# Optimization experiments

Hardware: AMD Instinct MI355X
Metric: run time of the kernel (lower is better)

The kernel has to match this reference:

```python
"""One layer of a hybrid decoder trunk with parallel head groups (Hymba-style integration).

Inputs:  x (BATCH, SEQ, D_MODEL) float32 residual stream, mem (BATCH, MEM_LEN, D_MODEL) float32
         memory tokens, plus per-layer parameters (leading DEPTH axis) and one shared T5
         relative-bias table.
Output:  (BATCH, SEQ, D_MODEL).

Layer:  h = RMSNorm_pre(x); one combined input projection of h is partitioned into
  * dilated sliding-window attention heads (LongNet mixture of (window, dilation) =
    (128,1),(512,4),(2048,16); keys gathered by stride, causal; the three pattern outputs
    of each head are combined weighted by their softmax denominators; T5 bias on logits)
  * GLA heads (chunked gated linear attention, low-rank data-dependent decay)
  * memory cross-attention heads (4 heads into 256 memory tokens)
  * a SiLU gate path of the full mixing width (Mamba-block style widening)
concatenated over head groups, gated, projected once, post-RMSNorm, added to residual.
"""
import math
import jax, jax.numpy as jnp
from jax import lax
import numpy as np

D_MODEL = 2048
BATCH = 2
SEQ = 4096
DEPTH = 1

HEAD_DIM = 64
N_HEADS_DIL = 12
DIL_PATTERNS = ((128, 1), (512, 4), (2048, 16))
DIL_BLOCK = 128
N_HEADS_GLA = 4
GLA_DK = 128
GLA_DV = 256
GLA_GATE_RANK = 16
GLA_TAU = 16.0
GLA_CHUNK = 64
N_HEADS_MEM = 4
MEM_LEN = 256
REL_BUCKETS = 32
REL_MAX_DIST = 2048
EPS = 1e-6
NEG_INF = -1e30

D_DIL = N_HEADS_DIL * HEAD_DIM
D_GLA_K = N_HEADS_GLA * GLA_DK
D_GLA_V = N_HEADS_GLA * GLA_DV
D_MEM = N_HEADS_MEM * HEAD_DIM
D_MIX = D_DIL + D_GLA_V + D_MEM
IN_SIZES = (D_DIL, D_DIL, D_DIL,
            D_GLA_K, D_GLA_K, D_GLA_V,
            GLA_GATE_RANK,
            D_MEM,
            D_MIX)
D_IN_PROJ = sum(IN_SIZES)
IN_SPLIT_IDX = tuple(int(i) for i in np.cumsum(IN_SIZES)[:-1])


def rmsnorm(x, w):
    xf = x.astype(jnp.float32)
    y = xf * lax.rsqrt(jnp.mean(xf * xf, axis=-1, keepdims=True) + EPS)
    return (y * w.astype(jnp.float32)).astype(x.dtype)


def t5_bucket(dist):
    """Causal T5 bucketing of non-negative distances into REL_BUCKETS log-spaced buckets."""
    max_exact = REL_BUCKETS // 2
    n = jnp.maximum(dist, 1).astype(jnp.float32)
    large = max_exact + (jnp.log(n / max_exact) / math.log(REL_MAX_DIST / max_exact)
                         * (REL_BUCKETS - max_exact)).astype(jnp.int32)
    large = jnp.minimum(large, REL_BUCKETS - 1)
    return jnp.where(dist < max_exact, dist, large)


def dilated_attention(q, k, v, rel_bias):
    """q,k,v: (B,S,H,Dh), q pre-scaled. rel_bias: (REL_BUCKETS, H). Returns (B,S,H,Dh)."""
    B, S, H, Dh = q.shape
    BLK = DIL_BLOCK
    i = jnp.arange(BLK)[:, None]
    m = jnp.arange(2 * BLK)[None, :]
    rel = i - m + BLK
    outs, lses = [], []
    for window, dil in DIL_PATTERNS:
        back = window // dil
        assert back <= BLK
        L = S // dil
        nb = -(-L // BLK)
        Lp = nb * BLK

        def to_sub(t):
            return t.reshape(B, L, dil, H, Dh).transpose(0, 2, 3, 1, 4)

        qs, ks, vs = to_sub(q), to_sub(k), to_sub(v)
        qb = jnp.pad(qs, ((0, 0),) * 3 + ((0, Lp - L), (0, 0))).reshape(B, dil, H, nb, BLK, Dh)

        def band(t):
            tp = jnp.pad(t, ((0, 0),) * 3 + ((BLK, Lp - L), (0, 0)))
            prev = tp[..., :Lp, :].reshape(B, dil, H, nb, BLK, Dh)
            cur = tp[..., BLK:, :].reshape(B, dil, H, nb, BLK, Dh)
            return jnp.concatenate([prev, cur], axis=-2)

        kb, vb = band(ks), band(vs)
        key_idx = jnp.arange(nb)[:, None, None] * BLK - BLK + m[None]
        mask = (rel >= 0)[None] & (rel <= back)[None] & (key_idx >= 0)
        bias = rel_bias.astype(jnp.float32)[t5_bucket(jnp.clip(rel, 0, back) * dil)]
        bias = bias.transpose(2, 0, 1)
        logits = jnp.einsum('bghnqc,bghnkc->bghnqk', qb.astype(jnp.float32), kb.astype(jnp.float32))
        logits = logits + bias[None, None, :, None]
        logits = jnp.where(mask[None, None, None], logits, NEG_INF)
        mx = jnp.max(logits, axis=-1, keepdims=True)
        p = jnp.exp(logits - mx)
        den = jnp.sum(p, axis=-1, keepdims=True)
        o = jnp.einsum('bghnqk,bghnkc->bghnqc', p, vb.astype(jnp.float32)) / den
        lse = (mx + jnp.log(den))[..., 0]
        o = o.reshape(B, dil, H, Lp, Dh)[..., :L, :].transpose(0, 3, 1, 2, 4).reshape(B, S, H, Dh)
        lse = lse.reshape(B, dil, H, Lp)[..., :L].transpose(0, 3, 1, 2).reshape(B, S, H)
        outs.append(o)
        lses.append(lse)
    w = jax.nn.softmax(jnp.stack(lses, axis=0), axis=0)
    out = jnp.sum(w[..., None] * jnp.stack(outs, axis=0), axis=0)
    return out.astype(q.dtype)


def gla_attention(q, k, v, log_alpha, norm_w):
    """Chunked gated linear attention. q,k,log_alpha: (B,S,H,dk), v: (B,S,H,dv)."""
    B, S, H, dk = q.shape
    dv = v.shape[-1]
    C = GLA_CHUNK
    N = S // C
    f32 = lambda t: t.astype(jnp.float32).reshape(B, N, C, H, t.shape[-1])
    qc, kc, vc, la = f32(q), f32(k), f32(v), f32(log_alpha)
    b = jnp.cumsum(la, axis=2)
    b_last = b[:, :, -1:]
    q_t = qc * jnp.exp(b)
    k_t = kc * jnp.exp(-b)
    k_s = kc * jnp.exp(b_last - b)
    causal = jnp.tril(jnp.ones((C, C), dtype=bool))
    A = jnp.einsum('bnqhc,bnkhc->bnhqk', q_t, k_t)
    A = jnp.where(causal, A, 0.0)
    o_intra = jnp.einsum('bnhqk,bnkhv->bnqhv', A, vc)
    kv = jnp.einsum('bnkhc,bnkhv->bnhcv', k_s, vc)
    decay = jnp.exp(b_last[:, :, 0])

    def step(state, inp):
        dec, kv_n = inp
        return dec[..., None] * state + kv_n, state

    _, states = lax.scan(step, jnp.zeros((B, H, dk, dv), jnp.float32),
                         (jnp.moveaxis(decay, 1, 0), jnp.moveaxis(kv, 1, 0)))
    states = jnp.moveaxis(states, 0, 1)
    o_inter = jnp.einsum('bnqhc,bnhcv->bnqhv', q_t, states)
    o = (o_intra + o_inter).reshape(B, S, H, dv)
    return rmsnorm(o, norm_w).astype(q.dtype)


def memory_attention(q, mem_n, w_mem_kv):
    """q: (B,S,Hm,Dh) pre-scaled; mem_n: (B,M,D). Returns (B,S,Hm,Dh)."""
    B, M, _ = mem_n.shape
    kv = mem_n @ w_mem_kv
    mk, mv = jnp.split(kv, 2, axis=-1)
    mk = mk.reshape(B, M, N_HEADS_MEM, HEAD_DIM)
    mv = mv.reshape(B, M, N_HEADS_MEM, HEAD_DIM)
    logits = jnp.einsum('bshc,bmhc->bhsm', q.astype(jnp.float32), mk.astype(jnp.float32))
    p = jax.nn.softmax(logits, axis=-1)
    return jnp.einsum('bhsm,bmhc->bshc', p, mv.astype(jnp.float32)).astype(q.dtype)


def setup_inputs(seed: int = 0) -> dict:
    key = jax.random.key(seed)
    ks = jax.random.split(key, 12)
    nrm = lambda k, shape, s: jax.random.normal(k, shape, jnp.float32) * s
    return {
        "x": nrm(ks[0], (BATCH, SEQ, D_MODEL), 1.0),
        "mem": nrm(ks[1], (BATCH, MEM_LEN, D_MODEL), 1.0),
        "norm_pre_w": 1.0 + nrm(ks[2], (DEPTH, D_MODEL), 0.02),
        "w_in": nrm(ks[3], (DEPTH, D_MODEL, D_IN_PROJ), D_MODEL ** -0.5),
        "rel_bias": nrm(ks[4], (REL_BUCKETS, N_HEADS_DIL), 0.1),
        "w_gla_gate2": nrm(ks[5], (DEPTH, GLA_GATE_RANK, D_GLA_K), GLA_GATE_RANK ** -0.5),
        "b_gla_gate": nrm(ks[6], (DEPTH, D_GLA_K), 0.1),
        "gla_norm_w": 1.0 + nrm(ks[7], (DEPTH, GLA_DV), 0.02),
        "mem_norm_w": 1.0 + nrm(ks[8], (DEPTH, D_MODEL), 0.02),
        "w_mem_kv": nrm(ks[9], (DEPTH, D_MODEL, 2 * D_MEM), D_MODEL ** -0.5),
        "w_out": nrm(ks[10], (DEPTH, D_MIX, D_MODEL), D_MIX ** -0.5),
        "norm_post_w": 1.0 + nrm(ks[11], (DEPTH, D_MODEL), 0.02),
    }


def reference(x, mem, norm_pre_w, w_in, rel_bias, w_gla_gate2, b_gla_gate, gla_norm_w,
              mem_norm_w, w_mem_kv, w_out, norm_post_w):
    B, S, _ = x.shape
    for l in range(DEPTH):
        h = rmsnorm(x, norm_pre_w[l])
        proj = h @ w_in[l]
        dq, dk, dv, gq, gk, gv, g_lr, mq, gate = jnp.split(proj, IN_SPLIT_IDX, axis=-1)
        a = dilated_attention(dq.reshape(B, S, N_HEADS_DIL, HEAD_DIM) * (HEAD_DIM ** -0.5),
                              dk.reshape(B, S, N_HEADS_DIL, HEAD_DIM),
                              dv.reshape(B, S, N_HEADS_DIL, HEAD_DIM), rel_bias)
        log_alpha = jax.nn.log_sigmoid((g_lr @ w_gla_gate2[l] + b_gla_gate[l]).astype(jnp.float32)) / GLA_TAU
        o_gla = gla_attention(gq.reshape(B, S, N_HEADS_GLA, GLA_DK) * (GLA_DK ** -0.5),
                              gk.reshape(B, S, N_HEADS_GLA, GLA_DK),
                              gv.reshape(B, S, N_HEADS_GLA, GLA_DV),
                              log_alpha.reshape(B, S, N_HEADS_GLA, GLA_DK), gla_norm_w[l])
        o_mem = memory_attention(mq.reshape(B, S, N_HEADS_MEM, HEAD_DIM) * (HEAD_DIM ** -0.5),
                                 rmsnorm(mem, mem_norm_w[l]), w_mem_kv[l])
        mix = jnp.concatenate([a.reshape(B, S, D_DIL), o_gla.reshape(B, S, D_GLA_V),
                               o_mem.reshape(B, S, D_MEM)], axis=-1)
        y = (mix * jax.nn.silu(gate)) @ w_out[l]
        x = x + rmsnorm(y, norm_post_w[l])
    return x
```

## Files before the change

### kernel.hip

```cpp
#include <hip/hip_runtime.h>
#include <cstdint>
#include <cstdio>
#include <cmath>

constexpr int BATCH = 2, SEQ = 4096, DM = 2048, M = BATCH * SEQ;
constexpr int NH_DIL = 12, HD = 64, D_DIL = 768;
constexpr int NH_GLA = 4, GDK = 128, GDV = 256, GRANK = 16, D_GK = 512, D_GV = 1024;
constexpr int NH_MEM = 4, MEML = 256, D_MEM = 256;
constexpr int D_MIX = 2048, NPROJ = 6672;
constexpr int C_DQ = 0, C_DK = 768, C_DV = 1536, C_GQ = 2304, C_GK = 2816, C_GV = 3328, C_LR = 4352, C_MQ = 4368, C_GATE = 4624;
constexpr float EPS = 1e-6f;

typedef unsigned short bf16_t;
__device__ __forceinline__ unsigned f2bf(float f) { unsigned u = __builtin_bit_cast(unsigned, f); return (u + 0x7fffu + ((u >> 16) & 1u)) >> 16; }
__device__ __forceinline__ float bf2f(unsigned short h) { return __builtin_bit_cast(float, ((unsigned)h) << 16); }
__device__ __forceinline__ float bfround(float f) { return bf2f((unsigned short)f2bf(f)); }

constexpr size_t MiB = 1u << 20;
constexpr size_t WS_CTL = 0;
constexpr size_t WS_RSTDX = 1 * MiB, WS_RSTDM = 1 * MiB + 64 * 1024, WS_BIAS = 1 * MiB + 128 * 1024, WS_DEC = 1 * MiB + 512 * 1024;
constexpr size_t WS_GLR = 2 * MiB, WS_MK = 2 * MiB + 512 * 1024, WS_MV = 2 * MiB + 768 * 1024, WS_LSE = 3 * MiB, WS_MEMB = 5 * MiB;
constexpr size_t WS_WOUT = 8 * MiB, WS_WMEM = 16 * MiB, WS_WIN = 18 * MiB, WS_XB = 45 * MiB;
constexpr size_t WS_DQ = 77 * MiB, WS_DK = 89 * MiB, WS_DV = 101 * MiB, WS_OP = 113 * MiB;
constexpr size_t WS_GQ = 149 * MiB, WS_GK = 157 * MiB, WS_GV = 165 * MiB, WS_MQ = 181 * MiB, WS_SG = 185 * MiB, WS_MIXG = 217 * MiB;
constexpr size_t WS_KV = 18 * MiB, WS_SN = 50 * MiB, WS_Y = 82 * MiB;

__global__ void k_prep_rows(const float* __restrict__ x, bf16_t* __restrict__ xb, float* __restrict__ rstd, int nrows) {
    const int wave = (blockIdx.x * blockDim.x + threadIdx.x) >> 6, lane = threadIdx.x & 63;
    if (wave >= nrows) return;
    const float* xr = x + (size_t)wave * DM;
    float s = 0.f;
    for (int i = lane; i < DM; i += 64) { float v = xr[i]; s += v * v; xb[(size_t)wave * DM + i] = (bf16_t)f2bf(v); }
    for (int o = 32; o > 0; o >>= 1) s += __shfl_xor(s, o);
    if (lane == 0) rstd[wave] = 1.0f / sqrtf(s / DM + EPS);
}

__global__ void __launch_bounds__(256) k_gemm_naive(const bf16_t* __restrict__ A, const float* __restrict__ B, const float* __restrict__ kw,
                                                    const float* __restrict__ rs, int Mr, int N, int K, int mode, unsigned char* ws) {
    __shared__ float As[16][64 + 1];
    __shared__ float Bs[16][64 + 1];
    const int tx = threadIdx.x & 15, ty = threadIdx.x >> 4;
    const int m0 = blockIdx.y * 64, n0 = blockIdx.x * 64;
    float acc[4][4] = {};
    for (int k0 = 0; k0 < K; k0 += 16) {
        for (int i = threadIdx.x; i < 64 * 16; i += 256) {
            const int r = i >> 4, kk = i & 15;
            As[kk][r] = bf2f(A[(size_t)(m0 + r) * K + k0 + kk]);
        }
        for (int i = threadIdx.x; i < 64 * 16; i += 256) {
            const int kk = i >> 6, c = i & 63;
            const int n = n0 + c;
            float v = 0.f;
            if (n < N) { v = B[(size_t)(k0 + kk) * N + n]; if (kw) v *= kw[k0 + kk]; v = bfround(v); }
            Bs[kk][c] = v;
        }
        __syncthreads();
#pragma unroll
        for (int kk = 0; kk < 16; ++kk) {
            float a[4], b[4];
#pragma unroll
            for (int i = 0; i < 4; ++i) { a[i] = As[kk][ty * 4 + i]; b[i] = Bs[kk][tx * 4 + i]; }
#pragma unroll
            for (int i = 0; i < 4; ++i)
#pragma unroll
                for (int j = 0; j < 4; ++j) acc[i][j] += a[i] * b[j];
        }
        __syncthreads();
    }
    for (int i = 0; i < 4; ++i) {
        const int m = m0 + ty * 4 + i;
        const float r = rs ? rs[m] : 1.f;
        for (int j = 0; j < 4; ++j) {
            const int n = n0 + tx * 4 + j;
            if (n >= N) continue;
            const float v = acc[i][j] * r;
            if (mode == 0) {
                if (n < C_DK) ((bf16_t*)(ws + WS_DQ))[(size_t)m * 768 + n] = (bf16_t)f2bf(v * 0.125f);
                else if (n < C_DV) ((bf16_t*)(ws + WS_DK))[(size_t)m * 768 + (n - C_DK)] = (bf16_t)f2bf(v);
                else if (n < C_GQ) ((bf16_t*)(ws + WS_DV))[(size_t)m * 768 + (n - C_DV)] = (bf16_t)f2bf(v);
                else if (n < C_GK) ((bf16_t*)(ws + WS_GQ))[(size_t)m * 512 + (n - C_GQ)] = (bf16_t)f2bf(v * 0.08838834764831845f);
                else if (n < C_GV) ((bf16_t*)(ws + WS_GK))[(size_t)m * 512 + (n - C_GK)] = (bf16_t)f2bf(v);
                else if (n < C_LR) ((bf16_t*)(ws + WS_GV))[(size_t)m * 1024 + (n - C_GV)] = (bf16_t)f2bf(v);
                else if (n < C_MQ) ((float*)(ws + WS_GLR))[(size_t)m * 16 + (n - C_LR)] = v;
                else if (n < C_GATE) ((bf16_t*)(ws + WS_MQ))[(size_t)m * 256 + (n - C_MQ)] = (bf16_t)f2bf(v * 0.125f);
                else ((bf16_t*)(ws + WS_SG))[(size_t)m * 2048 + (n - C_GATE)] = (bf16_t)f2bf(v / (1.f + __expf(-v)));
            } else if (mode == 1) {
                if (n < 256) ((bf16_t*)(ws + WS_MK))[(size_t)m * 256 + n] = (bf16_t)f2bf(v);
                else ((bf16_t*)(ws + WS_MV))[(size_t)m * 256 + (n - 256)] = (bf16_t)f2bf(v);
            } else {
                ((float*)(ws + WS_Y))[(size_t)m * N + n] = v;
            }
        }
    }
}

__device__ __forceinline__ int t5_bucket(int dist) {
    if (dist < 16) return dist;
    const double v = log((double)dist / 16.0) / log(128.0) * 16.0;
    int large = 16 + (int)v;
    return large < 31 ? large : 31;
}

__global__ void k_bias_table(const float* __restrict__ rel_bias, float* __restrict__ T) {
    const int i = blockIdx.x * blockDim.x + threadIdx.x;
    if (i >= 3 * 12 * 132) return;
    const int rel = i % 132, h = (i / 132) % 12, p = i / (132 * 12);
    const int dil = p == 0 ? 1 : (p == 1 ? 4 : 16);
    float v = 0.f;
    if (rel <= 128) v = rel_bias[t5_bucket(rel * dil) * 12 + h];
    T[i] = v;
}

__global__ void __launch_bounds__(256) k_dil_attn_naive(const bf16_t* __restrict__ DQ, const bf16_t* __restrict__ DK, const bf16_t* __restrict__ DV, const float* __restrict__ T,
                                 bf16_t* __restrict__ OP, float* __restrict__ LSE) {
    const int i = blockIdx.x * blockDim.x + threadIdx.x;
    if (i >= M * 12 * 3) return;
    const int h = i % 12, m = (i / 12) % M, p = i / (12 * M);
    const int b = m / SEQ, t = m % SEQ;
    const int dil = p == 0 ? 1 : (p == 1 ? 4 : 16);
    float q[64];
    for (int d = 0; d < 64; ++d) q[d] = bf2f(DQ[(size_t)m * 768 + h * 64 + d]);
    float mx = -1e30f, l = 0.f, o[64];
    for (int d = 0; d < 64; ++d) o[d] = 0.f;
    for (int rel = 0; rel <= 128; ++rel) {
        const int tk = t - rel * dil;
        if (tk < 0) break;
        const size_t km = (size_t)(b * SEQ + tk);
        float s = 0.f;
        for (int d = 0; d < 64; ++d) s += q[d] * bf2f(DK[km * 768 + h * 64 + d]);
        s += T[(p * 12 + h) * 132 + rel];
        const float mn = fmaxf(mx, s), a = __expf(mx - mn), pe = __expf(s - mn);
        l = l * a + pe;
        for (int d = 0; d < 64; ++d) o[d] = o[d] * a + pe * bf2f(DV[km * 768 + h * 64 + d]);
        mx = mn;
    }
    const float inv = 1.f / l;
    for (int d = 0; d < 64; ++d) OP[(size_t)p * M * 768 + (size_t)m * 768 + h * 64 + d] = (bf16_t)f2bf(o[d] * inv);
    LSE[((size_t)p * M + m) * 12 + h] = mx + __logf(l);
}

__global__ void k_dil_combine(const bf16_t* __restrict__ OP, const float* __restrict__ LSE, const bf16_t* __restrict__ SG, bf16_t* __restrict__ MIXG) {
    const int i = blockIdx.x * blockDim.x + threadIdx.x;
    if (i >= M * 768) return;
    const int c = i % 768, m = i / 768, h = c / 64;
    float l0 = LSE[((size_t)0 * M + m) * 12 + h], l1 = LSE[((size_t)1 * M + m) * 12 + h], l2 = LSE[((size_t)2 * M + m) * 12 + h];
    const float mx = fmaxf(l0, fmaxf(l1, l2));
    const float w0 = __expf(l0 - mx), w1 = __expf(l1 - mx), w2 = __expf(l2 - mx);
    const float o = (w0 * bf2f(OP[(size_t)m * 768 + c]) + w1 * bf2f(OP[(size_t)M * 768 + (size_t)m * 768 + c]) + w2 * bf2f(OP[(size_t)2 * M * 768 + (size_t)m * 768 + c])) / (w0 + w1 + w2);
    MIXG[(size_t)m * 2048 + c] = (bf16_t)f2bf(o * bf2f(SG[(size_t)m * 2048 + c]));
}

__global__ void __launch_bounds__(256) k_mem_attn_naive(const bf16_t* __restrict__ MQ, const bf16_t* __restrict__ MK, const bf16_t* __restrict__ MV, const bf16_t* __restrict__ SG, bf16_t* __restrict__ MIXG) {
    const int i = blockIdx.x * blockDim.x + threadIdx.x;
    if (i >= M * 4) return;
    const int h = i % 4, m = i / 4, b = m / SEQ;
    float q[64];
    for (int d = 0; d < 64; ++d) q[d] = bf2f(MQ[(size_t)m * 256 + h * 64 + d]);
    float mx = -1e30f, l = 0.f, o[64];
    for (int d = 0; d < 64; ++d) o[d] = 0.f;
    for (int j = 0; j < MEML; ++j) {
        const size_t km = (size_t)(b * MEML + j);
        float s = 0.f;
        for (int d = 0; d < 64; ++d) s += q[d] * bf2f(MK[km * 256 + h * 64 + d]);
        const float mn = fmaxf(mx, s), a = __expf(mx - mn), pe = __expf(s - mn);
        l = l * a + pe;
        for (int d = 0; d < 64; ++d) o[d] = o[d] * a + pe * bf2f(MV[km * 256 + h * 64 + d]);
        mx = mn;
    }
    const float inv = 1.f / l;
    for (int d = 0; d < 64; ++d) { const int c = 1792 + h * 64 + d; MIXG[(size_t)m * 2048 + c] = (bf16_t)f2bf(o[d] * inv * bf2f(SG[(size_t)m * 2048 + c])); }
}

__global__ void __launch_bounds__(256) k_gla_naive(const bf16_t* __restrict__ GQ, const bf16_t* __restrict__ GK, const bf16_t* __restrict__ GV, const float* __restrict__ GLR,
                                                   const float* __restrict__ w2, const float* __restrict__ bg, const float* __restrict__ gnw, const bf16_t* __restrict__ SG, bf16_t* __restrict__ MIXG) {
    __shared__ float sq[128], sk[128], sa[128], red[4];
    const int b = blockIdx.x / 4, h = blockIdx.x % 4, v = threadIdx.x;
    float S[128];
#pragma unroll
    for (int c = 0; c < 128; ++c) S[c] = 0.f;
    float wcol[16]; float bgc = 0.f;
    if (v < 128) { for (int j = 0; j < 16; ++j) wcol[j] = w2[j * 512 + h * 128 + v]; bgc = bg[h * 128 + v]; }
    const float gw = gnw[v];
    for (int t = 0; t < SEQ; ++t) {
        const size_t m = (size_t)b * SEQ + t;
        if (v < 128) {
            float z = bgc;
            for (int j = 0; j < 16; ++j) z += GLR[m * 16 + j] * wcol[j];
            const float ls = fminf(z, 0.f) - log1pf(__expf(-fabsf(z)));
            sa[v] = __expf(ls * (1.f / 16.f));
            sq[v] = bf2f(GQ[m * 512 + h * 128 + v]);
            sk[v] = bf2f(GK[m * 512 + h * 128 + v]);
        }
        __syncthreads();
        const float vv = bf2f(GV[m * 1024 + h * 256 + v]);
        float o = 0.f;
#pragma unroll
        for (int c = 0; c < 128; ++c) { S[c] = sa[c] * S[c] + sk[c] * vv; o += sq[c] * S[c]; }
        float s2 = o * o;
        for (int of = 32; of > 0; of >>= 1) s2 += __shfl_xor(s2, of);
        if ((v & 63) == 0) red[v >> 6] = s2;
        __syncthreads();
        const float tot = red[0] + red[1] + red[2] + red[3];
        const float r = 1.f / sqrtf(tot / 256.f + EPS);
        const int c = 768 + h * 256 + v;
        MIXG[m * 2048 + c] = (bf16_t)f2bf(o * r * gw * bf2f(SG[m * 2048 + c]));
    }
}

__global__ void k_final(const float* __restrict__ x, const float* __restrict__ Y, const float* __restrict__ w, float* __restrict__ out) {
    const int wave = (blockIdx.x * blockDim.x + threadIdx.x) >> 6, lane = threadIdx.x & 63;
    if (wave >= M) return;
    const float* yr = Y + (size_t)wave * DM;
    float s = 0.f;
    for (int i = lane; i < DM; i += 64) { float v = yr[i]; s += v * v; }
    for (int o = 32; o > 0; o >>= 1) s += __shfl_xor(s, o);
    const float r = 1.0f / sqrtf(s / DM + EPS);
    for (int i = lane; i < DM; i += 64) out[(size_t)wave * DM + i] = x[(size_t)wave * DM + i] + yr[i] * r * w[i];
}

namespace pg8 {
#define PG8_LAS __attribute__((address_space(3)))
typedef unsigned short bf16_t;
typedef short bf16x8 __attribute__((ext_vector_type(8)));
typedef float f32x4 __attribute__((ext_vector_type(4)));
typedef unsigned u32x4 __attribute__((ext_vector_type(4)));
constexpr int BM = 256, BK = 64, HALF = 128, HTB = HALF * BK * 2  , STAGE_BYTES = 8 * HTB, NXCD = 8, WGM = 8;

__host__ __device__ __forceinline__ int lds_byte(int r, int c) { const int st = (r >> 4) * 2 + (c >> 5), rr = r & 15, cc = c & 31, ob = rr * 64 + cc * 2; return st * 1024 + (ob ^ (((ob >> 9) & 1) << 5)); }
__host__ __device__ __forceinline__ void stage_rc(int b, int& R, int& C) { const int st = b / 1024, sb = b % 1024, swz = sb ^ (((sb >> 9) & 1) << 5); R = (st >> 1) * 16 + swz / 64; C = (st & 1) * 32 + (swz % 64) / 2; }
__host__ __device__ __forceinline__ int perm32(int rho) { const int n = rho >> 4, i = rho & 15; return 8 * (i >> 2) + 4 * n + (i & 3); }

struct Unit { int pm, pn; };
struct Gemm { const bf16_t* A; const bf16_t* Bt; int M, N, K; };

struct StaticOrder {
    int nM, nN, nwg, G, c;
    __host__ __device__ void init(int M, int N, int G_, int c_) { nM = M / BM; nN = N / BM; nwg = nM * nN; G = G_; c = c_; }
    __host__ __device__ bool next(int i, Unit& u) const {
        const long L = (long)i * G + c; if (L >= nwg) return false;
        int wgid = (int)L; { const int q = nwg / NXCD, r = nwg % NXCD, xcd = wgid % NXCD, off = wgid / NXCD; wgid = (xcd < r ? xcd * (q + 1) : r * (q + 1) + (xcd - r) * q) + off; }
        const int nig = WGM * nN, gid = wgid / nig, fm = gid * WGM, gsz = (nM - fm) < WGM ? (nM - fm) : WGM;
        u.pm = fm + ((wgid % nig) % gsz); u.pn = (wgid % nig) / gsz; return true;
    }
    __device__ __forceinline__ void a_ready(const Unit&) const {}
    __device__ __forceinline__ void done(const Unit&) const {}
};


__device__ __forceinline__ unsigned cvt_pk_bf16(float lo, float hi) { unsigned r; asm volatile("v_cvt_pk_bf16_f32 %0, %1, %2" : "=v"(r) : "v"(lo), "v"(hi)); return r; }

struct EpiProj {
    static constexpr bool PERM = true, AFTER_DRAIN = false;
    unsigned char* ws; const float* rstd;
    __device__ __forceinline__ void operator()(const f32x4 (&acc)[2][2][4][2], const Unit& u, int wr, int wc, int fr, int fq) const {
        const int row0 = u.pm * BM + wr * 64 + fr; const int t = u.pn;
        bf16_t* base; int ldc, coff; float sc = 1.f; int act = 0;
        if (t < 3)       { base = (bf16_t*)(ws + WS_DQ); ldc = 768;  coff = t * 256;        sc = 0.125f; }
        else if (t < 6)  { base = (bf16_t*)(ws + WS_DK); ldc = 768;  coff = (t - 3) * 256; }
        else if (t < 9)  { base = (bf16_t*)(ws + WS_DV); ldc = 768;  coff = (t - 6) * 256; }
        else if (t < 11) { base = (bf16_t*)(ws + WS_GQ); ldc = 512;  coff = (t - 9) * 256;  sc = 0.08838834764831845f; }
        else if (t < 13) { base = (bf16_t*)(ws + WS_GK); ldc = 512;  coff = (t - 11) * 256; }
        else if (t < 17) { base = (bf16_t*)(ws + WS_GV); ldc = 1024; coff = (t - 13) * 256; }
        else if (t == 17){ base = (bf16_t*)(ws + WS_MQ); ldc = 256;  coff = 0;              sc = 0.125f; }
        else if (t < 26) { base = (bf16_t*)(ws + WS_SG); ldc = 2048; coff = (t - 18) * 256; act = 1; }
        else             { base = nullptr; ldc = 16; coff = 0; act = 2; }
        if (act == 2) {
            if (wc == 0 && fq < 2) {
                float* G = (float*)(ws + WS_GLR);
#pragma unroll
                for (int ai = 0; ai < 2; ++ai)
#pragma unroll
                    for (int m = 0; m < 4; ++m) { const int r = row0 + ai * HALF + m * 16; const float rs = rstd[r];
                        *(f32x4*)(G + (size_t)r * 16 + 8 * fq) = acc[ai][0][m][0] * rs; *(f32x4*)(G + (size_t)r * 16 + 8 * fq + 4) = acc[ai][0][m][1] * rs; }
            }
            return;
        }
        const int col0 = coff + wc * 32 + 8 * fq;
#pragma unroll
        for (int ai = 0; ai < 2; ++ai)
#pragma unroll
            for (int m = 0; m < 4; ++m) { const int r = row0 + ai * HALF + m * 16; const float rs = rstd[r] * sc; bf16_t* rowp = base + (size_t)r * ldc + col0;
#pragma unroll
                for (int bj = 0; bj < 2; ++bj) { f32x4 v0 = acc[ai][bj][m][0] * rs, v1 = acc[ai][bj][m][1] * rs;
                    if (act == 1) {
#pragma unroll
                        for (int i = 0; i < 4; ++i) { v0[i] = v0[i] * __builtin_amdgcn_rcpf(1.f + __expf(-v0[i])); v1[i] = v1[i] * __builtin_amdgcn_rcpf(1.f + __expf(-v1[i])); }
                    }
                    u32x4 w; w.x = cvt_pk_bf16(v0[0], v0[1]); w.y = cvt_pk_bf16(v0[2], v0[3]); w.z = cvt_pk_bf16(v1[0], v1[1]); w.w = cvt_pk_bf16(v1[2], v1[3]);
                    *(u32x4*)(rowp + bj * HALF) = w; } }
    }
};
struct EpiMemKV {
    static constexpr bool PERM = true, AFTER_DRAIN = false;
    unsigned char* ws; const float* rstd;
    __device__ __forceinline__ void operator()(const f32x4 (&acc)[2][2][4][2], const Unit& u, int wr, int wc, int fr, int fq) const {
        const int row0 = u.pm * BM + wr * 64 + fr;
        bf16_t* base = (bf16_t*)(ws + (u.pn == 0 ? WS_MK : WS_MV));
        const int col0 = wc * 32 + 8 * fq;
#pragma unroll
        for (int ai = 0; ai < 2; ++ai)
#pragma unroll
            for (int m = 0; m < 4; ++m) { const int r = row0 + ai * HALF + m * 16; const float rs = rstd[r]; bf16_t* rowp = base + (size_t)r * 256 + col0;
#pragma unroll
                for (int bj = 0; bj < 2; ++bj) { const f32x4 v0 = acc[ai][bj][m][0] * rs, v1 = acc[ai][bj][m][1] * rs;
                    u32x4 w; w.x = cvt_pk_bf16(v0[0], v0[1]); w.y = cvt_pk_bf16(v0[2], v0[3]); w.z = cvt_pk_bf16(v1[0], v1[1]); w.w = cvt_pk_bf16(v1[2], v1[3]);
                    *(u32x4*)(rowp + bj * HALF) = w; } }
    }
};
struct EpiF32 {
    static constexpr bool PERM = false, AFTER_DRAIN = false;
    float* O; int ldc;
    __device__ __forceinline__ void operator()(const f32x4 (&acc)[2][2][4][2], const Unit& u, int wr, int wc, int fr, int fq) const {
        const int row0 = u.pm * BM + wr * 64 + fr, col0 = u.pn * BM + wc * 32 + 4 * fq;
#pragma unroll
        for (int ai = 0; ai < 2; ++ai)
#pragma unroll
            for (int m = 0; m < 4; ++m) { float* rowp = O + (size_t)(row0 + ai * HALF + m * 16) * ldc + col0;
#pragma unroll
                for (int bj = 0; bj < 2; ++bj)
#pragma unroll
                    for (int n = 0; n < 2; ++n) *(f32x4*)(rowp + bj * HALF + n * 16) = acc[ai][bj][m][n]; }
    }
};

template <class Epi, class Sched, bool ALIGN_EPI = false, bool SP2 = false>
__device__ __forceinline__ void gemm_phase(PG8_LAS unsigned char* lds, const Gemm g, const Sched& S, const Epi& E) {
    const int tid = threadIdx.x, wid = __builtin_amdgcn_readfirstlane(tid >> 6), lane = tid & 63, wr = wid >> 2, wc = wid & 3, fr = lane & 15, fq = lane >> 4;
    const int K = g.K, nt = K / BK;
    unsigned voffA[2], voffB[2];
#pragma unroll
    for (int i = 0; i < 2; ++i) { int R, C; stage_rc(tid * 16 + i * 8192, R, C); const int Rb = Epi::PERM ? ((R & ~31) + perm32(R & 31)) : R;
        voffA[i] = (unsigned)(R * K + C) * 2u; voffB[i] = (unsigned)(Rb * K + C) * 2u; }
    const size_t kstep = (size_t)(BK * 2);
    const size_t hstep = (size_t)HALF * K * 2;
    const size_t tstep = 2 * hstep;
    const unsigned ldsw = (unsigned)wid * 1024u;
    const int aoff = lds_byte(wr * 64 + fr, fq * 8), boff = lds_byte(wc * 32 + fr, fq * 8);
#define PG8_SA(b, h) (((b) * 2 + (h)) * HTB)
#define PG8_SB(b, h) ((4 + (b) * 2 + (h)) * HTB)
#define PG8_STAGE(bufoff, gbase, voff) do { _Pragma("unroll") for (int _i = 0; _i < 2; ++_i) \
        __builtin_amdgcn_global_load_lds((const unsigned*)((const char*)(gbase) + (voff)[_i]), (PG8_LAS unsigned*)(lds + (bufoff) + ldsw + _i * 8192), 16, 0, 0); } while (0)
#define PG8_LDA(dst, b, h) do { _Pragma("unroll") for (int m = 0; m < 4; ++m) _Pragma("unroll") for (int k = 0; k < 2; ++k) dst[m][k] = *(const PG8_LAS bf16x8*)(lds + PG8_SA(b, h) + aoff + m * 2048 + k * 1024); } while (0)
#define PG8_LDB(dst, b, h) do { _Pragma("unroll") for (int n = 0; n < 2; ++n) _Pragma("unroll") for (int k = 0; k < 2; ++k) dst[n][k] = *(const PG8_LAS bf16x8*)(lds + PG8_SB(b, h) + boff + n * 2048 + k * 1024); } while (0)
#define PG8_MMA(ai, bj, At, Bt) do { __builtin_amdgcn_s_setprio(1); _Pragma("unroll") for (int m = 0; m < 4; ++m) _Pragma("unroll") for (int n = 0; n < 2; ++n) _Pragma("unroll") for (int k = 0; k < 2; ++k) \
        acc[ai][bj][m][n] = __builtin_amdgcn_mfma_f32_16x16x32_bf16(Bt[n][k], At[m][k], acc[ai][bj][m][n], 0, 0, 0); __builtin_amdgcn_s_setprio(0); } while (0)
#define PG8_WAIT_V(n) asm volatile("s_waitcnt vmcnt(" #n ")" ::: "memory")
#define PG8_WAIT_L(n) asm volatile("s_waitcnt lgkmcnt(" #n ")" ::: "memory")
#define PG8_BAR __builtin_amdgcn_s_barrier()
#define PG8_SCHED __builtin_amdgcn_sched_barrier(0)
    Unit cur, nxt; int ui = 0;
    if (!S.next(0, cur)) return;
    f32x4 acc[2][2][4][2];
#pragma unroll
    for (int a = 0; a < 2; ++a)
#pragma unroll
        for (int b = 0; b < 2; ++b)
#pragma unroll
            for (int m = 0; m < 4; ++m)
#pragma unroll
                for (int n = 0; n < 2; ++n) acc[a][b][m][n] = (f32x4){0.f, 0.f, 0.f, 0.f};
    bf16x8 At[4][2], B0[2][2], B1[2][2];
    const char* cA = (const char*)g.A + (size_t)cur.pm * tstep; const char* cB = (const char*)g.Bt + (size_t)cur.pn * tstep;
    S.a_ready(cur);
    if constexpr (SP2) {
        PG8_STAGE(PG8_SB(0, 0), cB, voffB); PG8_STAGE(PG8_SB(0, 1), cB + hstep, voffB); PG8_STAGE(PG8_SA(0, 0), cA, voffA); PG8_STAGE(PG8_SA(0, 1), cA + hstep, voffA);
        if (wr == 1) PG8_BAR;
        PG8_WAIT_V(2); PG8_BAR;
        PG8_STAGE(PG8_SB(1, 0), cB + kstep, voffB); PG8_STAGE(PG8_SA(1, 0), cA + kstep, voffA); PG8_STAGE(PG8_SB(1, 1), cB + hstep + kstep, voffB);
        PG8_WAIT_V(6); PG8_BAR;
    } else {
        PG8_STAGE(PG8_SB(0, 0), cB, voffB); PG8_STAGE(PG8_SA(0, 0), cA, voffA); PG8_STAGE(PG8_SB(0, 1), cB + hstep, voffB); PG8_STAGE(PG8_SA(0, 1), cA + hstep, voffA);
        if (wr == 1) PG8_BAR;
        PG8_WAIT_V(4); PG8_BAR;
        PG8_STAGE(PG8_SB(1, 0), cB + kstep, voffB); PG8_STAGE(PG8_SA(1, 0), cA + kstep, voffA); PG8_STAGE(PG8_SB(1, 1), cB + hstep + kstep, voffB);
        PG8_WAIT_V(6); PG8_BAR;
    }
    for (;;) {
        const bool has_next = S.next(ui + 1, nxt);
        const char* nA = has_next ? (const char*)g.A + (size_t)nxt.pm * tstep : cA; const char* nB = has_next ? (const char*)g.Bt + (size_t)nxt.pn * tstep : cB;
        for (int t = 0; t < nt; t += 2) {
            const bool last = (t == nt - 2);
            const char* a1 = cA + (size_t)(t + 1) * kstep;
            const char* a2 = last ? nA : cA + (size_t)(t + 2) * kstep; const char* b2 = last ? nB : cB + (size_t)(t + 2) * kstep;
            const char* a3 = a2 + kstep; const char* b3 = b2 + kstep;
            if (last && has_next) S.a_ready(nxt);
            if constexpr (SP2) {
            PG8_LDB(B0, 0, 0); PG8_LDB(B1, 0, 1); PG8_SCHED; PG8_LDA(At, 0, 0); PG8_STAGE(PG8_SA(1, 1), a1 + hstep, voffA);
            PG8_WAIT_V(8); PG8_WAIT_L(0); PG8_BAR; PG8_MMA(0, 0, At, B0); PG8_MMA(0, 1, At, B1); PG8_BAR; PG8_SCHED;
            PG8_LDA(At, 0, 1); PG8_STAGE(PG8_SB(0, 0), b2, voffB); PG8_STAGE(PG8_SB(0, 1), b2 + hstep, voffB); PG8_STAGE(PG8_SA(0, 0), a2, voffA);
            PG8_WAIT_V(8); PG8_WAIT_L(0); PG8_BAR; PG8_MMA(1, 0, At, B0); PG8_MMA(1, 1, At, B1); PG8_BAR; PG8_SCHED;
            PG8_LDB(B0, 1, 0); PG8_LDB(B1, 1, 1); PG8_SCHED; PG8_LDA(At, 1, 0); PG8_STAGE(PG8_SA(0, 1), a2 + hstep, voffA);
            PG8_WAIT_V(8); PG8_WAIT_L(0); PG8_BAR; PG8_MMA(0, 0, At, B0); PG8_MMA(0, 1, At, B1); PG8_BAR; PG8_SCHED;
            PG8_LDA(At, 1, 1); PG8_STAGE(PG8_SB(1, 0), b3, voffB); PG8_STAGE(PG8_SB(1, 1), b3 + hstep, voffB); PG8_STAGE(PG8_SA(1, 0), a3, voffA);
            PG8_WAIT_V(8); PG8_WAIT_L(0); PG8_BAR; PG8_MMA(1, 0, At, B0); PG8_MMA(1, 1, At, B1); PG8_BAR; PG8_SCHED;
            } else {
            PG8_LDB(B0, 0, 0); PG8_SCHED; PG8_LDA(At, 0, 0); PG8_STAGE(PG8_SA(1, 1), a1 + hstep, voffA);
            PG8_WAIT_L(8); PG8_BAR; PG8_WAIT_L(0); PG8_MMA(0, 0, At, B0); PG8_BAR; PG8_SCHED;
            PG8_LDB(B1, 0, 1); PG8_STAGE(PG8_SB(0, 0), b2, voffB);
            PG8_BAR; PG8_WAIT_L(0); PG8_MMA(0, 1, At, B1); PG8_BAR;
            PG8_LDA(At, 0, 1); PG8_STAGE(PG8_SA(0, 0), a2, voffA);
            PG8_BAR; PG8_WAIT_L(0); PG8_MMA(1, 0, At, B0); PG8_BAR; PG8_SCHED;
            PG8_STAGE(PG8_SB(0, 1), b2 + hstep, voffB);
            PG8_WAIT_V(6); PG8_BAR; PG8_MMA(1, 1, At, B1); PG8_BAR;
            PG8_LDB(B0, 1, 0); PG8_SCHED; PG8_LDA(At, 1, 0); PG8_STAGE(PG8_SA(0, 1), a2 + hstep, voffA);
            PG8_WAIT_L(8); PG8_BAR; PG8_WAIT_L(0); PG8_MMA(0, 0, At, B0); PG8_BAR; PG8_SCHED;
            PG8_LDB(B1, 1, 1); PG8_STAGE(PG8_SB(1, 0), b3, voffB);
            PG8_BAR; PG8_WAIT_L(0); PG8_MMA(0, 1, At, B1); PG8_BAR;
            PG8_LDA(At, 1, 1); PG8_STAGE(PG8_SA(1, 0), a3, voffA);
            PG8_BAR; PG8_WAIT_L(0); PG8_MMA(1, 0, At, B0); PG8_BAR; PG8_SCHED;
            PG8_STAGE(PG8_SB(1, 1), b3 + hstep, voffB);
            PG8_WAIT_V(6); PG8_BAR; PG8_MMA(1, 1, At, B1); PG8_BAR;
            }
        }
        if constexpr (ALIGN_EPI) { if (wr == 0) PG8_BAR; }
        if constexpr (!Epi::AFTER_DRAIN) { E(acc, cur, wr, wc, fr, fq); S.done(cur); }
        if (!has_next) break;
#pragma unroll
        for (int a = 0; a < 2; ++a)
#pragma unroll
            for (int b = 0; b < 2; ++b)
#pragma unroll
                for (int m = 0; m < 4; ++m)
#pragma unroll
                    for (int n = 0; n < 2; ++n) acc[a][b][m][n] = (f32x4){0.f, 0.f, 0.f, 0.f};
        cur = nxt; cA = nA; cB = nB; ++ui;
        if constexpr (ALIGN_EPI) { if (wr == 1) PG8_BAR; }
    }
    PG8_WAIT_V(0);
    if constexpr (!ALIGN_EPI) { if (wr == 0) PG8_BAR; }
    PG8_BAR;
    if constexpr (Epi::AFTER_DRAIN) { E.fused(acc, cur, wr, wc, fr, fq, lds, wid, lane); S.done(cur); }
#undef PG8_SA
#undef PG8_SB
#undef PG8_STAGE
#undef PG8_LDA
#undef PG8_LDB
#undef PG8_MMA
#undef PG8_WAIT_V
#undef PG8_WAIT_L
#undef PG8_BAR
#undef PG8_SCHED
}
}

#ifndef PG8_SP2
#define PG8_SP2 true
#endif
#ifndef PG8_ALIGN
#define PG8_ALIGN true
#endif

#define GAS __attribute__((address_space(1)))
#define LAS __attribute__((address_space(3)))
typedef unsigned v4u __attribute__((ext_vector_type(4)));
typedef float f32x4 __attribute__((ext_vector_type(4)));
typedef short bf16x8 __attribute__((ext_vector_type(8)));
typedef GAS unsigned gu32;
typedef GAS unsigned long long gu64;
#define RLX_AGENT __ATOMIC_RELAXED, __HIP_MEMORY_SCOPE_AGENT
#define LDS_WAIT() asm volatile("s_waitcnt lgkmcnt(0)" ::: "memory")
#define VM_WAIT() asm volatile("s_waitcnt vmcnt(0)" ::: "memory")

#define XB_TMO      128
#define XB_XCNT(j)  (256  + 64 * (j))
#define XB_XSUB(j)  (1280 + 64 * (j))
#define XB_XGEN(j)  (2304 + 64 * (j))
#define XB_TOP      3328
#define XB_TOPGEN   3392
#define XCD_BAR_WORDS 3456
#define XB_SPIN_CAP (1u << 18)

__device__ __forceinline__ unsigned xb_ld(unsigned* p)              { return __hip_atomic_load(p, __ATOMIC_RELAXED, __HIP_MEMORY_SCOPE_AGENT); }
__device__ __forceinline__ unsigned xb_add(unsigned* p, unsigned v) { return __hip_atomic_fetch_add(p, v, __ATOMIC_RELAXED, __HIP_MEMORY_SCOPE_AGENT); }
__device__ __forceinline__ unsigned xb_xcc_id() { return (unsigned)__builtin_amdgcn_s_getreg((3 << 11) | 20) & 0xFu; }
#define XB_SPIN(cond, bar) do { unsigned _sp = 0; while (cond) { __builtin_amdgcn_s_sleep(1); \
    if ((++_sp & 255u) == 0u) { if (xb_ld(&(bar)[XB_TMO])) break; if (_sp > XB_SPIN_CAP) { atomicAdd(&(bar)[XB_TMO], 1u); break; } } } } while (0)

struct XcdBarrier {
    unsigned* bar; unsigned x;
    volatile LAS unsigned* st;
};

__device__ __forceinline__ XcdBarrier xcd_barrier_post(unsigned* bar, volatile LAS unsigned* st) {
    XcdBarrier b; b.bar = bar; b.x = xb_xcc_id(); b.st = st;
    if (threadIdx.x == 0) (void)xb_add(&bar[XB_XCNT(b.x)], 1u);
    return b;
}
__device__ __forceinline__ void xcd_barrier_complete(unsigned* bar, unsigned x, unsigned& nloc, unsigned& nx) {
    const unsigned G = gridDim.x * gridDim.y * gridDim.z;
    unsigned sum, cnt, mine, sp = 0u;
    for (;;) {
        sum = 0u; cnt = 0u; mine = 0u;
#pragma unroll
        for (unsigned j = 0; j < 16; ++j) { const unsigned c = xb_ld(&bar[XB_XCNT(j)]); sum += c; cnt += (c > 0u) ? 1u : 0u; mine = (j == x) ? c : mine; }
        if (sum == G) break;
        __builtin_amdgcn_s_sleep(1);
        if ((++sp & 255u) == 0u) { if (xb_ld(&bar[XB_TMO])) break; if (sp > XB_SPIN_CAP) { atomicAdd(&bar[XB_TMO], 1u); break; } }
    }
    nloc = mine > 0u ? mine : 1u; nx = cnt > 0u ? cnt : 1u;
}

__device__ __forceinline__ void xcd_barrier(const XcdBarrier& b) {
    asm volatile("s_waitcnt vmcnt(0)" ::: "memory");
    __syncthreads();
    if (threadIdx.x == 0) {
        unsigned* bar = b.bar;
        __builtin_amdgcn_s_waitcnt(0);
        unsigned nloc = b.st[0], nx = b.st[1];
        if (nloc == 0u) { xcd_barrier_complete(bar, b.x, nloc, nx); b.st[0] = nloc; b.st[1] = nx; }
        const unsigned old = xb_add(&bar[XB_XSUB(b.x)], 1u);
        const unsigned gen = old / nloc;
        if (old + 1u == (gen + 1u) * nloc) {
            __builtin_amdgcn_fence(__ATOMIC_RELEASE, "agent");
            asm volatile("s_waitcnt vmcnt(0)" ::: "memory");
            const unsigned og = xb_add(&bar[XB_TOP], 1u);
            const unsigned tg = og / nx;
            if (og + 1u == (tg + 1u) * nx) xb_add(&bar[XB_TOPGEN], 1u);
            else XB_SPIN(xb_ld(&bar[XB_TOPGEN]) == tg, bar);
            __builtin_amdgcn_fence(__ATOMIC_ACQUIRE, "agent");
            xb_add(&bar[XB_XGEN(b.x)], 1u);
            asm volatile("s_waitcnt vmcnt(0)" ::: "memory");
        } else {
            XB_SPIN(xb_ld(&bar[XB_XGEN(b.x)]) == gen, bar);
            __builtin_amdgcn_fence(__ATOMIC_ACQUIRE, "agent");
            asm volatile("s_waitcnt vmcnt(0)" ::: "memory");
        }
    }
    __syncthreads();
}

#ifndef STEP
#define STEP 3
#endif
#ifndef ONE_LAUNCH
#define ONE_LAUNCH 1
#endif
constexpr int NWAVES = 8;
constexpr int LDS_BYTES = 147456;
constexpr int RING_OFF = 0, RING_BYTES = 131072;
constexpr int MISC_OFF = RING_BYTES + 320;
constexpr int CW_BAR = 4096;
constexpr size_t CTL_ZERO_BYTES = 64 * 1024;

struct Frame {
    LAS unsigned char* lds;
    volatile LAS unsigned* MISC;
    int tid, lane, wave, vcu, G;
};

__device__ __forceinline__ float wave_sum(float v) {
#pragma unroll
    for (int o = 1; o < 64; o <<= 1) v += __shfl_xor(v, o);
    return v;
}
__device__ __forceinline__ unsigned pk2(float lo, float hi) { return f2bf(lo) | (f2bf(hi) << 16); }

__device__ __forceinline__ void p0_transpose_item(const float* __restrict__ W, int K, int Nsrc, int n_src0, bf16_t* __restrict__ WT, int n_dst0, const float* __restrict__ kw,
                                                  LAS float* scr, int kb, int nb, int lane, int ncols_valid) {
    const int k0 = 64 * kb, n0 = 32 * nb;
#pragma unroll 8
    for (int i = 0; i < 32; ++i) { const int kk = 2 * i + (lane >> 5); const int nn = lane & 31;
        float v = 0.f; if (nn < ncols_valid) { v = W[(size_t)(k0 + kk) * Nsrc + n_src0 + n0 + nn]; if (kw) v *= kw[k0 + kk]; }
        scr[kk * 33 + nn] = v; }
    LDS_WAIT(); asm volatile("" ::: "memory");
    const int c = lane & 7;
#pragma unroll
    for (int j = 0; j < 4; ++j) { const int n = (lane >> 3) + 8 * j; const LAS float* s = scr + (8 * c) * 33 + n;
        v4u o; o.x = pk2(s[0 * 33], s[1 * 33]); o.y = pk2(s[2 * 33], s[3 * 33]); o.z = pk2(s[4 * 33], s[5 * 33]); o.w = pk2(s[6 * 33], s[7 * 33]);
        *(GAS v4u*)(WT + (size_t)(n_dst0 + n0 + n) * K + k0 + 8 * c) = o; }
    LDS_WAIT(); asm volatile("" ::: "memory");
}
__device__ __forceinline__ void row_to_bf16(const float* xrow, bf16_t* orow, float* rstd_out, int lane) {
    const GAS f32x4* xr = (const GAS f32x4*)xrow + lane;
    f32x4 v[8]; float s = 0.f;
#pragma unroll
    for (int j = 0; j < 8; ++j) { v[j] = xr[64 * j]; s += (v[j].x * v[j].x + v[j].y * v[j].y) + (v[j].z * v[j].z + v[j].w * v[j].w); }
    s = wave_sum(s);
    GAS unsigned long long* o8 = (GAS unsigned long long*)orow + lane;
#pragma unroll
    for (int j = 0; j < 8; ++j) o8[64 * j] = (unsigned long long)pk2(v[j].x, v[j].y) | ((unsigned long long)pk2(v[j].z, v[j].w) << 32);
    if (lane == 0) *rstd_out = 1.0f / sqrtf(s * (1.f / DM) + EPS);
}


typedef float f32x16 __attribute__((ext_vector_type(16)));
typedef short s16x4 __attribute__((ext_vector_type(4)));
typedef short v4i16_t __attribute__((ext_vector_type(4)));
__device__ __forceinline__ int crow(int r, int h) { return (r & 3) + 8 * (r >> 2) + 4 * h; }
__device__ __forceinline__ unsigned cvtpk(float lo, float hi) { typedef float f2 __attribute__((ext_vector_type(2))); typedef __bf16 b2 __attribute__((ext_vector_type(2)));
    f2 v = {lo, hi}; b2 b = __builtin_convertvector(v, b2); return __builtin_bit_cast(unsigned, b); }
__device__ __forceinline__ bf16x8 frag_row(const LAS unsigned char* tile, int pitch, int row0, int kbyte0, int lane) {
    return *(const LAS bf16x8*)(tile + (row0 + (lane & 31)) * pitch + kbyte0 + 16 * (lane >> 5));
}
__device__ __forceinline__ bf16x8 frag_tr(const LAS unsigned char* tile, int pitch, int kb_lo, int kb_step, int col0, int lane) {
    const LAS unsigned char* p = tile + (kb_lo + ((lane & 15) >> 2)) * pitch + (col0 + 16 * ((lane >> 4) & 1) + 4 * (lane & 3)) * 2;
    const s16x4 lo = __builtin_bit_cast(s16x4, __builtin_amdgcn_ds_read_tr16_b64_v4i16((LAS v4i16_t*)p));
    const s16x4 hi = __builtin_bit_cast(s16x4, __builtin_amdgcn_ds_read_tr16_b64_v4i16((LAS v4i16_t*)(p + kb_step * pitch)));
    return (bf16x8){lo[0], lo[1], lo[2], lo[3], hi[0], hi[1], hi[2], hi[3]};
}
__device__ __forceinline__ bf16x8 acc_frag(const f32x16& X, int s) {
    v4u w; w.x = cvtpk(X[8 * s + 0], X[8 * s + 1]); w.y = cvtpk(X[8 * s + 2], X[8 * s + 3]); w.z = cvtpk(X[8 * s + 4], X[8 * s + 5]); w.w = cvtpk(X[8 * s + 6], X[8 * s + 7]);
    return __builtin_bit_cast(bf16x8, w);
}
#define MFMA32(a, b, c) __builtin_amdgcn_mfma_f32_32x32x16_bf16((a), (b), (c), 0, 0, 0)

constexpr int KPITCH = 144, VPITCH = 192;
constexpr float LOG2E = 1.4426950408889634f;

template <int NT, bool DIL>
__device__ __forceinline__ void attn_wave(const LAS unsigned char* Kt, const LAS unsigned char* Vt, int krow0, const bf16x8 (&qf)[4], const LAS float* Tb, int ksub0, int lane,
                                          f32x16 (&o)[2], float& m_out, float& l_out) {
    const int q = lane & 31, h = lane >> 5;
    float m = -1e30f;
#pragma unroll 1
    for (int kt = 0; kt < NT; ++kt) {
        f32x16 X = {};
#pragma unroll
        for (int d0 = 0; d0 < 4; ++d0) X = MFMA32(frag_row(Kt, KPITCH, krow0 + 32 * kt, 32 * d0, lane), qf[d0], X);
        float tm = -1e30f;
#pragma unroll
        for (int r = 0; r < 16; ++r) {
            float s = X[r];
            if (DIL) { const int key = crow(r, h); const int dist = 128 - 32 * kt + q - key; const bool ok = (dist >= 0) && (dist <= 128) && (ksub0 + 32 * kt + key >= 0);
                const int di = dist < 0 ? 0 : (dist > 128 ? 128 : dist); s = ok ? s + Tb[di] : -1e30f; }
            tm = fmaxf(tm, s);
        }
        m = fmaxf(m, tm);
    }
    m = fmaxf(m, __shfl_xor(m, 32));
    float l = 0.f; o[0] = (f32x16){}; o[1] = (f32x16){};
    const float mb = m * LOG2E;
#pragma unroll 1
    for (int kt = 0; kt < NT; ++kt) {
        f32x16 X = {};
#pragma unroll
        for (int d0 = 0; d0 < 4; ++d0) X = MFMA32(frag_row(Kt, KPITCH, krow0 + 32 * kt, 32 * d0, lane), qf[d0], X);
#pragma unroll
        for (int r = 0; r < 16; ++r) {
            float s = X[r]; bool ok = true;
            if (DIL) { const int key = crow(r, h); const int dist = 128 - 32 * kt + q - key; ok = (dist >= 0) && (dist <= 128) && (ksub0 + 32 * kt + key >= 0);
                const int di = dist < 0 ? 0 : (dist > 128 ? 128 : dist); s = s + Tb[di]; }
            const float p = ok ? __builtin_amdgcn_exp2f(s * LOG2E - mb) : 0.f;
            l += p; X[r] = p;
        }
#pragma unroll
        for (int s2 = 0; s2 < 2; ++s2) { const bf16x8 pf = acc_frag(X, s2);
#pragma unroll
            for (int db = 0; db < 2; ++db) o[db] = MFMA32(frag_tr(Vt, VPITCH, krow0 + 32 * kt + 16 * s2 + 4 * h, 8, 32 * db, lane), pf, o[db]); }
    }
    l += __shfl_xor(l, 32);
    m_out = m; l_out = l;
}

template <class RowFn>
__device__ __forceinline__ void stage_kv(LAS unsigned char* Kt, LAS unsigned char* Vt, const bf16_t* gK, const bf16_t* gV, int gpitch, int nrows, int tid, RowFn grow) {
    for (int i = tid; i < nrows * 8; i += NWAVES * 64) { const int row = i >> 3, ch = i & 7; const long g = grow(row);
        v4u kv = {0u, 0u, 0u, 0u}, vv = {0u, 0u, 0u, 0u};
        if (g >= 0) { kv = *(const GAS v4u*)(gK + (size_t)g * gpitch + ch * 8); vv = *(const GAS v4u*)(gV + (size_t)g * gpitch + ch * 8); }
        *(LAS v4u*)(Kt + row * KPITCH + ch * 16) = kv; *(LAS v4u*)(Vt + row * VPITCH + ch * 16) = vv; }
}

constexpr int ATT_K_OFF = 0, ATT_V_OFF = 384 * KPITCH, ATT_T_OFF = ATT_V_OFF + 384 * VPITCH;
constexpr int N_DIL_UNITS = 3 * 2 * 12 * 16, N_MEM_UNITS = 2 * 4 * 16;

__device__ __forceinline__ void dil_attn_unit(Frame& F, unsigned char* ws, int u) {
    const int j = u & 15, hd = (u >> 4) % 12, b = ((u >> 4) / 12) & 1, p = (u >> 4) / 24;
    const int dil = p == 0 ? 1 : (p == 1 ? 4 : 16), nblk = 16 / dil;
    const int cls = j / nblk, blk = j % nblk, l0 = blk * 256;
    LAS unsigned char* Kt = F.lds + ATT_K_OFF; LAS unsigned char* Vt = F.lds + ATT_V_OFF; LAS float* Tb = (LAS float*)(F.lds + ATT_T_OFF);
    const bf16_t* gQ = (const bf16_t*)(ws + WS_DQ) + hd * 64; const bf16_t* gK = (const bf16_t*)(ws + WS_DK) + hd * 64; const bf16_t* gV = (const bf16_t*)(ws + WS_DV) + hd * 64;
    const long rowb = (long)b * SEQ;
    stage_kv(Kt, Vt, gK, gV, 768, 384, F.tid, [&](int row) -> long { const int ls = l0 - 128 + row; return ls < 0 ? -1L : rowb + (long)ls * dil + cls; });
    if (F.tid < 132) Tb[F.tid] = ((const float*)(ws + WS_BIAS))[(p * 12 + hd) * 132 + F.tid];
    const int q = F.lane & 31, h = F.lane >> 5;
    const int qsub0 = l0 + 32 * F.wave;
    const long mrow = rowb + (long)(qsub0 + q) * dil + cls;
    bf16x8 qf[4];
#pragma unroll
    for (int d0 = 0; d0 < 4; ++d0) qf[d0] = *(const GAS bf16x8*)(gQ + (size_t)mrow * 768 + 16 * d0 + 8 * h);
    __syncthreads();
    f32x16 o[2]; float m, l;
    attn_wave<5, true>(Kt, Vt, 32 * F.wave, qf, Tb, qsub0 - 128, F.lane, o, m, l);
    const float inv = 1.f / l;
    bf16_t* O = (bf16_t*)(ws + WS_OP) + (size_t)p * M * 768 + (size_t)mrow * 768 + hd * 64;
#pragma unroll
    for (int db = 0; db < 2; ++db)
#pragma unroll
        for (int g = 0; g < 4; ++g) { const unsigned w0 = cvtpk(o[db][4 * g] * inv, o[db][4 * g + 1] * inv), w1 = cvtpk(o[db][4 * g + 2] * inv, o[db][4 * g + 3] * inv);
            *(GAS unsigned long long*)(O + 32 * db + 8 * g + 4 * h) = (unsigned long long)w0 | ((unsigned long long)w1 << 32); }
    if (h == 0) ((float*)(ws + WS_LSE))[((size_t)p * M + mrow) * 12 + hd] = m + __logf(l);
    __syncthreads();
}

__device__ __forceinline__ void mem_attn_unit(Frame& F, unsigned char* ws, int u) {
    const int blk = u & 15, hm = (u >> 4) & 3, b = u >> 6;
    LAS unsigned char* Kt = F.lds + ATT_K_OFF; LAS unsigned char* Vt = F.lds + ATT_V_OFF;
    const bf16_t* gQ = (const bf16_t*)(ws + WS_MQ) + hm * 64; const bf16_t* gK = (const bf16_t*)(ws + WS_MK) + hm * 64; const bf16_t* gV = (const bf16_t*)(ws + WS_MV) + hm * 64;
    stage_kv(Kt, Vt, gK, gV, 256, 256, F.tid, [&](int row) -> long { return (long)b * MEML + row; });
    const int q = F.lane & 31, h = F.lane >> 5;
    const long mrow = (long)b * SEQ + blk * 256 + 32 * F.wave + q;
    bf16x8 qf[4];
#pragma unroll
    for (int d0 = 0; d0 < 4; ++d0) qf[d0] = *(const GAS bf16x8*)(gQ + (size_t)mrow * 256 + 16 * d0 + 8 * h);
    __syncthreads();
    f32x16 o[2]; float m, l;
    attn_wave<8, false>(Kt, Vt, 0, qf, nullptr, 0, F.lane, o, m, l);
    const float inv = 1.f / l;
    const bf16_t* SG = (const bf16_t*)(ws + WS_SG) + (size_t)mrow * 2048 + 1792 + hm * 64; bf16_t* O = (bf16_t*)(ws + WS_MIXG) + (size_t)mrow * 2048 + 1792 + hm * 64;
#pragma unroll
    for (int db = 0; db < 2; ++db)
#pragma unroll
        for (int g = 0; g < 4; ++g) { const int c = 32 * db + 8 * g + 4 * h; const unsigned long long sg = *(const GAS unsigned long long*)(SG + c);
            const float g0 = bf2f((unsigned short)sg), g1 = bf2f((unsigned short)(sg >> 16)), g2 = bf2f((unsigned short)(sg >> 32)), g3 = bf2f((unsigned short)(sg >> 48));
            const unsigned w0 = cvtpk(o[db][4 * g] * inv * g0, o[db][4 * g + 1] * inv * g1), w1 = cvtpk(o[db][4 * g + 2] * inv * g2, o[db][4 * g + 3] * inv * g3);
            *(GAS unsigned long long*)(O + c) = (unsigned long long)w0 | ((unsigned long long)w1 << 32); }
    __syncthreads();
}

constexpr int GQT_PITCH = 272, GKS_PITCH = 320, GV_PITCH = 576, GOT_PITCH = 1040;
constexpr int N_GLA_UNITS = 8 * 64;
__device__ __forceinline__ void gla_a_unit(Frame& F, unsigned char* ws, const float* __restrict__ w2, const float* __restrict__ bg, int u) {
    const int n = u & 63, bh = u >> 6, b = bh >> 2, hg = bh & 3;
    const size_t m0 = (size_t)b * SEQ + 64 * n;
    LAS float* GL = (LAS float*)(F.lds);
    LAS float* GS = (LAS float*)(F.lds + 4096);
    LAS unsigned char* KS = F.lds + 8192;
    LAS unsigned char* VT = F.lds + 8192 + 64 * GKS_PITCH;
    bf16_t* GQ = (bf16_t*)(ws + WS_GQ); bf16_t* GK = (bf16_t*)(ws + WS_GK); const bf16_t* GV = (const bf16_t*)(ws + WS_GV);
    if (F.tid < 256) *(LAS f32x4*)(GL + 4 * F.tid) = *(const GAS f32x4*)((const float*)(ws + WS_GLR) + m0 * 16 + 4 * F.tid);
    for (int i = F.tid; i < 64 * 32; i += NWAVES * 64) { const int row = i >> 5, ch = i & 31;
        *(LAS v4u*)(VT + row * GV_PITCH + ch * 16) = *(const GAS v4u*)(GV + (m0 + row) * 1024 + hg * 256 + ch * 8); }
    const int c = F.tid & 127, tg = F.tid >> 7;
    float wc[16];
#pragma unroll
    for (int jj = 0; jj < 16; ++jj) wc[jj] = w2[jj * 512 + hg * 128 + c];
    const float bgc = bg[hg * 128 + c];
    __syncthreads();
    float bl[16]; float cum = 0.f;
#pragma unroll
    for (int tt = 0; tt < 16; ++tt) { const int t = tg * 16 + tt; float z = bgc;
#pragma unroll
        for (int j4 = 0; j4 < 4; ++j4) { const f32x4 g = *(const LAS f32x4*)(GL + t * 16 + 4 * j4); z += g[0] * wc[4 * j4] + g[1] * wc[4 * j4 + 1] + g[2] * wc[4 * j4 + 2] + g[3] * wc[4 * j4 + 3]; }
        const float ls = fminf(z, 0.f) - log1pf(__expf(-fabsf(z)));
        cum += ls * (1.f / 16.f); bl[tt] = cum; }
    GS[tg * 128 + c] = cum;
    __syncthreads();
    float off = 0.f, blast = 0.f;
#pragma unroll
    for (int g = 0; g < 4; ++g) { const float s = GS[g * 128 + c]; blast += s; if (g < tg) off += s; }
#pragma unroll
    for (int tt = 0; tt < 16; ++tt) { const int t = tg * 16 + tt; const float bt = off + bl[tt]; const size_t gi = (m0 + t) * 512 + hg * 128 + c;
        const float qv = bf2f(GQ[gi]), kv = bf2f(GK[gi]);
        GQ[gi] = (bf16_t)f2bf(qv * __expf(bt)); GK[gi] = (bf16_t)f2bf(kv * __expf(-bt));
        *(LAS bf16_t*)(KS + t * GKS_PITCH + c * 2) = (bf16_t)f2bf(kv * __expf(blast - bt)); }
    if (tg == 0) ((float*)(ws + WS_DEC))[(size_t)u * 128 + c] = __expf(blast);
    __syncthreads();
    const int h = F.lane >> 5;
    f32x16 acc[4] = {};
#pragma unroll
    for (int s = 0; s < 4; ++s) { const bf16x8 a = frag_tr(VT, GV_PITCH, 16 * s + 8 * h, 4, 32 * F.wave, F.lane);
#pragma unroll
        for (int cb = 0; cb < 4; ++cb) acc[cb] = MFMA32(a, frag_tr(KS, GKS_PITCH, 16 * s + 8 * h, 4, 32 * cb, F.lane), acc[cb]); }
    bf16_t* KV = (bf16_t*)(ws + WS_KV) + (size_t)u * 256 * 128;
#pragma unroll
    for (int cb = 0; cb < 4; ++cb)
#pragma unroll
        for (int r = 0; r < 16; ++r) KV[(size_t)(32 * F.wave + crow(r, h)) * 128 + 32 * cb + (F.lane & 31)] = (bf16_t)f2bf(acc[cb][r]);
    __syncthreads();
}
__device__ __forceinline__ void gla_scan_item(unsigned char* ws, int i) {
    const int c8 = i & 15, v = (i >> 4) & 255, bh = i >> 12;
    const bf16_t* KV = (const bf16_t*)(ws + WS_KV) + ((size_t)bh * 64 * 256 + v) * 128 + 8 * c8;
    bf16_t* SN = (bf16_t*)(ws + WS_SN) + ((size_t)bh * 64 * 256 + v) * 128 + 8 * c8;
    const float* DEC = (const float*)(ws + WS_DEC) + (size_t)bh * 64 * 128 + 8 * c8;
    float S[8] = {};
#pragma unroll 4
    for (int n = 0; n < 63; ++n) {
        const v4u kv = *(const GAS v4u*)(KV + (size_t)n * 256 * 128);
        const f32x4 d0 = *(const GAS f32x4*)(DEC + n * 128), d1 = *(const GAS f32x4*)(DEC + n * 128 + 4);
        S[0] = d0[0] * S[0] + bf2f((unsigned short)kv.x); S[1] = d0[1] * S[1] + bf2f((unsigned short)(kv.x >> 16));
        S[2] = d0[2] * S[2] + bf2f((unsigned short)kv.y); S[3] = d0[3] * S[3] + bf2f((unsigned short)(kv.y >> 16));
        S[4] = d1[0] * S[4] + bf2f((unsigned short)kv.z); S[5] = d1[1] * S[5] + bf2f((unsigned short)(kv.z >> 16));
        S[6] = d1[2] * S[6] + bf2f((unsigned short)kv.w); S[7] = d1[3] * S[7] + bf2f((unsigned short)(kv.w >> 16));
        v4u o; o.x = pk2(S[0], S[1]); o.y = pk2(S[2], S[3]); o.z = pk2(S[4], S[5]); o.w = pk2(S[6], S[7]);
        *(GAS v4u*)(SN + (size_t)(n + 1) * 256 * 128) = o;
    }
}
__device__ __forceinline__ void gla_c_unit(Frame& F, unsigned char* ws, const float* __restrict__ gnw, int u) {
    const int n = u & 63, bh = u >> 6, b = bh >> 2, hg = bh & 3;
    const size_t m0 = (size_t)b * SEQ + 64 * n;
    LAS unsigned char* QT = F.lds; LAS unsigned char* KT = F.lds + 64 * GQT_PITCH; LAS unsigned char* VT = F.lds + 128 * GQT_PITCH;
    LAS float* RED = (LAS float*)(F.lds + 128 * GQT_PITCH + 64 * GV_PITCH);
    LAS unsigned char* OT = F.lds;
    const bf16_t* GQ = (const bf16_t*)(ws + WS_GQ); const bf16_t* GK = (const bf16_t*)(ws + WS_GK); const bf16_t* GV = (const bf16_t*)(ws + WS_GV);
    for (int i = F.tid; i < 64 * 16; i += NWAVES * 64) { const int row = i >> 4, ch = i & 15; const size_t gi = (m0 + row) * 512 + hg * 128 + ch * 8;
        *(LAS v4u*)(QT + row * GQT_PITCH + ch * 16) = *(const GAS v4u*)(GQ + gi); *(LAS v4u*)(KT + row * GQT_PITCH + ch * 16) = *(const GAS v4u*)(GK + gi); }
    for (int i = F.tid; i < 64 * 32; i += NWAVES * 64) { const int row = i >> 5, ch = i & 31;
        *(LAS v4u*)(VT + row * GV_PITCH + ch * 16) = *(const GAS v4u*)(GV + (m0 + row) * 1024 + hg * 256 + ch * 8); }
    __syncthreads();
    const int q = F.lane & 31, h = F.lane >> 5, tb = F.wave & 1, vs = F.wave >> 1;
    f32x16 X[2] = {};
#pragma unroll
    for (int kt = 0; kt < 2; ++kt) if (kt <= tb) {
#pragma unroll
        for (int s = 0; s < 8; ++s) X[kt] = MFMA32(frag_row(KT, GQT_PITCH, 32 * kt, 32 * s, F.lane), frag_row(QT, GQT_PITCH, 32 * tb, 32 * s, F.lane), X[kt]);
        if (kt == tb) {
#pragma unroll
            for (int r = 0; r < 16; ++r) if (crow(r, h) > q) X[kt][r] = 0.f;
        }
    }
    f32x16 o[2] = {};
    const bf16_t* SN = (const bf16_t*)(ws + WS_SN) + (size_t)u * 256 * 128;
#pragma unroll
    for (int vb = 0; vb < 2; ++vb) { const int V = 2 * vs + vb;
#pragma unroll
        for (int kt = 0; kt < 2; ++kt) if (kt <= tb) {
#pragma unroll
            for (int s2 = 0; s2 < 2; ++s2) o[vb] = MFMA32(frag_tr(VT, GV_PITCH, 32 * kt + 16 * s2 + 4 * h, 8, 32 * V, F.lane), acc_frag(X[kt], s2), o[vb]); }
        if (n > 0) {
#pragma unroll
            for (int s = 0; s < 8; ++s) { const bf16x8 a = *(const GAS bf16x8*)(SN + (size_t)(32 * V + q) * 128 + 16 * s + 8 * h);
                o[vb] = MFMA32(a, frag_row(QT, GQT_PITCH, 32 * tb, 32 * s, F.lane), o[vb]); } }
    }
    float ss = 0.f;
#pragma unroll
    for (int vb = 0; vb < 2; ++vb)
#pragma unroll
        for (int r = 0; r < 16; ++r) ss += o[vb][r] * o[vb][r];
    ss += __shfl_xor(ss, 32);
    if (h == 0) RED[vs * 64 + 32 * tb + q] = ss;
    __syncthreads();
    const int tok = 32 * tb + q;
    const float tot = RED[tok] + RED[64 + tok] + RED[128 + tok] + RED[192 + tok];
    const float rstd = 1.0f / sqrtf(tot * (1.f / 256.f) + EPS);
#pragma unroll
    for (int vb = 0; vb < 2; ++vb)
#pragma unroll
        for (int g = 0; g < 4; ++g) { const int v0 = 32 * (2 * vs + vb) + 8 * g + 4 * h; const f32x4 w = *(const GAS f32x4*)(gnw + v0);
            f32x4 val; val[0] = o[vb][4 * g] * rstd * w[0]; val[1] = o[vb][4 * g + 1] * rstd * w[1]; val[2] = o[vb][4 * g + 2] * rstd * w[2]; val[3] = o[vb][4 * g + 3] * rstd * w[3];
            *(LAS f32x4*)(OT + tok * GOT_PITCH + v0 * 4) = val; }
    __syncthreads();
    for (int i = F.tid; i < 64 * 32; i += NWAVES * 64) { const int row = i >> 5, ch = i & 31; const size_t gi = (m0 + row) * 2048 + 768 + hg * 256 + ch * 8;
        const f32x4 a = *(const LAS f32x4*)(OT + row * GOT_PITCH + ch * 32), bq = *(const LAS f32x4*)(OT + row * GOT_PITCH + ch * 32 + 16);
        const v4u sg = *(const GAS v4u*)((const bf16_t*)(ws + WS_SG) + gi);
        v4u w; w.x = pk2(a[0] * bf2f((unsigned short)sg.x), a[1] * bf2f((unsigned short)(sg.x >> 16))); w.y = pk2(a[2] * bf2f((unsigned short)sg.y), a[3] * bf2f((unsigned short)(sg.y >> 16)));
        w.z = pk2(bq[0] * bf2f((unsigned short)sg.z), bq[1] * bf2f((unsigned short)(sg.z >> 16))); w.w = pk2(bq[2] * bf2f((unsigned short)sg.w), bq[3] * bf2f((unsigned short)(sg.w >> 16)));
        *(GAS v4u*)((bf16_t*)(ws + WS_MIXG) + gi) = w; }
    __syncthreads();
}

__device__ __forceinline__ void dil_combine_item(unsigned char* ws, int i) {
    const int c8 = i % 96, m = i / 96, hd = c8 >> 3;
    const float* LSE = (const float*)(ws + WS_LSE);
    const float l0 = LSE[((size_t)0 * M + m) * 12 + hd], l1 = LSE[((size_t)1 * M + m) * 12 + hd], l2 = LSE[((size_t)2 * M + m) * 12 + hd];
    const float mx = fmaxf(l0, fmaxf(l1, l2));
    float w0 = __expf(l0 - mx), w1 = __expf(l1 - mx), w2 = __expf(l2 - mx); const float inv = 1.f / (w0 + w1 + w2); w0 *= inv; w1 *= inv; w2 *= inv;
    const bf16_t* OP = (const bf16_t*)(ws + WS_OP) + (size_t)m * 768 + c8 * 8;
    const v4u a = *(const GAS v4u*)OP, bb = *(const GAS v4u*)(OP + (size_t)M * 768), cc = *(const GAS v4u*)(OP + (size_t)2 * M * 768);
    const v4u sg = *(const GAS v4u*)((const bf16_t*)(ws + WS_SG) + (size_t)m * 2048 + c8 * 8);
    v4u o;
#define CMB(f) { const float lo = (w0 * bf2f((unsigned short)a.f) + w1 * bf2f((unsigned short)bb.f) + w2 * bf2f((unsigned short)cc.f)) * bf2f((unsigned short)sg.f); \
                 const float hi = (w0 * bf2f((unsigned short)(a.f >> 16)) + w1 * bf2f((unsigned short)(bb.f >> 16)) + w2 * bf2f((unsigned short)(cc.f >> 16))) * bf2f((unsigned short)(sg.f >> 16)); o.f = pk2(lo, hi); }
    CMB(x) CMB(y) CMB(z) CMB(w)
#undef CMB
    *(GAS v4u*)((bf16_t*)(ws + WS_MIXG) + (size_t)m * 2048 + c8 * 8) = o;
}
__device__ __forceinline__ void final_row(const float* xrow, const float* yrow, const float* w, float* orow, int lane) {
    const GAS f32x4* yr = (const GAS f32x4*)yrow + lane; const GAS f32x4* xr = (const GAS f32x4*)xrow + lane; const GAS f32x4* wr = (const GAS f32x4*)w + lane;
    f32x4 v[8]; float s = 0.f;
#pragma unroll
    for (int j = 0; j < 8; ++j) { v[j] = yr[64 * j]; s += (v[j].x * v[j].x + v[j].y * v[j].y) + (v[j].z * v[j].z + v[j].w * v[j].w); }
    s = wave_sum(s);
    const float r = 1.0f / sqrtf(s * (1.f / DM) + EPS);
    GAS f32x4* o = (GAS f32x4*)orow + lane;
#pragma unroll
    for (int j = 0; j < 8; ++j) o[64 * j] = xr[64 * j] + v[j] * r * wr[64 * j];
}
struct Args { const float* in[12]; float* out; unsigned char* ws; int ph_lo, ph_hi; };

__device__ __forceinline__ void p0_prologue(Frame& F, const Args& a) {
    LAS float* scr = (LAS float*)(F.lds + RING_OFF + F.wave * 16384);
    const int gw = F.vcu * NWAVES + F.wave, NGW = F.G * NWAVES;
    unsigned char* ws = a.ws;
    bf16_t* WinT = (bf16_t*)(ws + WS_WIN); bf16_t* WoutT = (bf16_t*)(ws + WS_WOUT); bf16_t* WmemT = (bf16_t*)(ws + WS_WMEM);
    const float* w_in = a.in[3]; const float* npre = a.in[2]; const float* wmem = a.in[9]; const float* mnw = a.in[8]; const float* wout = a.in[10];
    constexpr int KB = DM / 64;
    constexpr int NB_A = 4352 / 32, NB_B = 2304 / 32, NB_C = 1, NB_MEM = 512 / 32, NB_OUT = 2048 / 32;
    constexpr int I_A = KB * NB_A, I_B = KB * NB_B, I_C = KB * NB_C, I_M = KB * NB_MEM, I_O = KB * NB_OUT;
    constexpr int NITEMS = I_A + I_B + I_C + I_M + I_O;
    for (int it = gw; it < NITEMS; it += NGW) {
        int r = it;
        if (r < I_A) { p0_transpose_item(w_in, DM, NPROJ, 0, WinT, 0, npre, scr, r / NB_A, r % NB_A, F.lane, 32); continue; } r -= I_A;
        if (r < I_B) { p0_transpose_item(w_in, DM, NPROJ, C_MQ, WinT, 4352, npre, scr, r / NB_B, r % NB_B, F.lane, 32); continue; } r -= I_B;
        if (r < I_C) { p0_transpose_item(w_in, DM, NPROJ, C_LR, WinT, 6656, npre, scr, r, 0, F.lane, 16); continue; } r -= I_C;
        if (r < I_M) { p0_transpose_item(wmem, DM, 512, 0, WmemT, 0, mnw, scr, r / NB_MEM, r % NB_MEM, F.lane, 32); continue; } r -= I_M;
        p0_transpose_item(wout, D_MIX, DM, 0, WoutT, 0, nullptr, scr, r / NB_OUT, r % NB_OUT, F.lane, 32);
    }
    { const int gt = F.vcu * (NWAVES * 64) + F.tid, NT = F.G * NWAVES * 64; GAS v4u* z = (GAS v4u*)(WinT + (size_t)6688 * DM);
      const int n16 = (6912 - 6688) * DM * 2 / 16;
      for (int i = gt; i < n16; i += NT) z[i] = (v4u){0u, 0u, 0u, 0u}; }
    bf16_t* xb = (bf16_t*)(ws + WS_XB); float* rstdx = (float*)(ws + WS_RSTDX);
    for (int m = gw; m < M; m += NGW) row_to_bf16(a.in[0] + (size_t)m * DM, xb + (size_t)m * DM, rstdx + m, F.lane);
    bf16_t* memb = (bf16_t*)(ws + WS_MEMB); float* rstdm = (float*)(ws + WS_RSTDM);
    for (int m = gw; m < 512; m += NGW) row_to_bf16(a.in[1] + (size_t)m * DM, memb + (size_t)m * DM, rstdm + m, F.lane);
    { const int gt = F.vcu * (NWAVES * 64) + F.tid, NT = F.G * NWAVES * 64; float* T = (float*)(ws + WS_BIAS); const float* rel_bias = a.in[4];
      for (int i = gt; i < 3 * 12 * 132; i += NT) { const int rel = i % 132, h = (i / 132) % 12, p = i / (132 * 12); const int dil = p == 0 ? 1 : (p == 1 ? 4 : 16);
          T[i] = rel <= 128 ? rel_bias[t5_bucket(rel * dil) * 12 + h] : 0.f; } }
}

__global__ void __launch_bounds__(NWAVES * 64, 2) fwd(Args args) {
    __shared__ __attribute__((aligned(16))) unsigned char lds_raw[LDS_BYTES];
    Frame F;
    F.lds = (LAS unsigned char*)lds_raw;
    F.MISC = (volatile LAS unsigned*)(F.lds + MISC_OFF);
    F.tid = threadIdx.x; F.lane = F.tid & 63; F.wave = __builtin_amdgcn_readfirstlane(F.tid >> 6);
    F.G = gridDim.x; { const int bx = blockIdx.x; F.vcu = (F.G % 8 == 0) ? (bx % 8) * (F.G / 8) + bx / 8 : bx; }
    unsigned char* ws = args.ws;
    gu32* ctl = (gu32*)(ws + WS_CTL);
    for (int u = F.tid; u < (LDS_BYTES - RING_BYTES) / 4; u += NWAVES * 64) ((LAS unsigned*)(F.lds + RING_BYTES))[u] = 0u;
    __syncthreads();
    const int lo = args.ph_lo, hi = args.ph_hi;
    const bool multi = (hi - lo) > 1;
    XcdBarrier bar; bar.bar = (unsigned*)(ctl + CW_BAR); bar.x = 0; bar.st = nullptr;
    if (multi) bar = xcd_barrier_post((unsigned*)(ctl + CW_BAR), F.MISC + 8);
#define IN(k) (lo <= (k) && (k) < hi)
#define BOTH(k) (IN(k) && IN((k) + 1))
    if (IN(0)) { p0_prologue(F, args); if (BOTH(0)) xcd_barrier(bar); }
    if (IN(1)) {
        { pg8::Gemm g{(const pg8::bf16_t*)(ws + WS_XB), (const pg8::bf16_t*)(ws + WS_WIN), M, 6912, DM}; pg8::StaticOrder S; S.init(M, 6912, F.G, (int)blockIdx.x);
          pg8::EpiProj E{ws, (const float*)(ws + WS_RSTDX)};
          pg8::gemm_phase<pg8::EpiProj, pg8::StaticOrder, PG8_ALIGN, PG8_SP2>(F.lds + RING_OFF, g, S, E); }
        { pg8::Gemm g{(const pg8::bf16_t*)(ws + WS_MEMB), (const pg8::bf16_t*)(ws + WS_WMEM), 512, 512, DM}; pg8::StaticOrder S; S.init(512, 512, F.G, (int)blockIdx.x);
          pg8::EpiMemKV E{ws, (const float*)(ws + WS_RSTDM)};
          pg8::gemm_phase<pg8::EpiMemKV, pg8::StaticOrder, PG8_ALIGN, PG8_SP2>(F.lds + RING_OFF, g, S, E); }
        if (BOTH(1)) xcd_barrier(bar);
    }
    if (IN(2)) {
        for (int u = F.vcu; u < N_DIL_UNITS; u += F.G) dil_attn_unit(F, ws, u);
        for (int u = F.vcu; u < N_MEM_UNITS; u += F.G) mem_attn_unit(F, ws, u);
#if STEP >= 2
        for (int u = F.vcu; u < N_GLA_UNITS; u += F.G) gla_a_unit(F, ws, args.in[5], args.in[6], u);
#endif
        if (BOTH(2)) xcd_barrier(bar);
    }
    if (IN(3)) {
        if (F.tid < 128) { for (int i = F.vcu * 128 + F.tid; i < 8 * 256 * 16; i += F.G * 128) gla_scan_item(ws, i); }
#if STEP >= 3
        else { for (int i = F.vcu * 384 + (F.tid - 128); i < M * 96; i += F.G * 384) dil_combine_item(ws, i); }
#endif
        if (BOTH(3)) xcd_barrier(bar);
    }
    if (IN(4)) {
        for (int u = F.vcu; u < N_GLA_UNITS; u += F.G) gla_c_unit(F, ws, args.in[7], u);
        if (BOTH(4)) xcd_barrier(bar);
    }
    if (IN(5)) {
        pg8::Gemm g{(const pg8::bf16_t*)(ws + WS_MIXG), (const pg8::bf16_t*)(ws + WS_WOUT), M, DM, D_MIX}; pg8::StaticOrder S; S.init(M, DM, F.G, (int)blockIdx.x);
        pg8::EpiF32 E{(float*)(ws + WS_Y), DM};
        pg8::gemm_phase<pg8::EpiF32, pg8::StaticOrder, PG8_ALIGN, PG8_SP2>(F.lds + RING_OFF, g, S, E);
        if (BOTH(5)) xcd_barrier(bar);
    }
    if (IN(6)) {
        const int gw = F.vcu * NWAVES + F.wave, NGW = F.G * NWAVES;
        for (int m = gw; m < M; m += NGW) final_row(args.in[0] + (size_t)m * DM, (const float*)(ws + WS_Y) + (size_t)m * DM, args.in[11], args.out + (size_t)m * DM, F.lane);
    }
#undef IN
#undef BOTH
}

extern "C" void kernel_launch(void* const* d_in, const int* in_sizes, int n_in, void* d_out, int out_size, void* d_ws, size_t ws_size, hipStream_t stream) {
    static int grid = 0;
    if (grid == 0) {
        int dev = 0, cus = 0;
        if (hipGetDevice(&dev) != hipSuccess || hipDeviceGetAttribute(&cus, hipDeviceAttributeMultiprocessorCount, dev) != hipSuccess) { fprintf(stderr, "kernel_launch: device query failed\n"); grid = -1; return; }
        grid = cus;
    }
    if (grid < 0) return;
    unsigned char* ws = (unsigned char*)d_ws; float* out = (float*)d_out;
    (void)hipMemsetAsync(ws + WS_CTL, 0, CTL_ZERO_BYTES, stream);
    Args a{};
    for (int i = 0; i < 12; ++i) a.in[i] = (const float*)d_in[i];
    a.out = out; a.ws = ws;
#define LAUNCH(lo_, hi_) do { a.ph_lo = (lo_); a.ph_hi = (hi_); hipLaunchKernelGGL(fwd, dim3(grid), dim3(NWAVES * 64), 0, stream, a); } while (0)
#if ONE_LAUNCH
    LAUNCH(0, 7);
#else
    LAUNCH(0, 1); LAUNCH(1, 2); LAUNCH(2, 3); LAUNCH(3, 4); LAUNCH(4, 5); LAUNCH(5, 6); LAUNCH(6, 7);
#endif
}
```

Baseline: 625.2 us.

## Fold memory KV projection into main GEMM and retune attention and GLA scan

The separate memory K/V GEMM phase is removed. Its tiles are appended to the main input-projection GEMM through a custom ProjOrder schedule, using a contiguous weight and activation layout, so one GEMM phase covers both. Query scales now include log2(e) so the attention kernels can use exp2. The dilated attention wave is restructured to keep all score tiles in registers and skip fully masked tiles. The GLA scan writes its prefix states in place instead of to a separate buffer. Debug macros for repeating phases (REP_PHASE, PREFIX_K) are added but stay inactive by default.

```diff
diff --git a/kernel.hip b/kernel.hip
--- a/kernel.hip
+++ b/kernel.hip
@@ -18,204 +18,18 @@
 
 constexpr size_t MiB = 1u << 20;
 constexpr size_t WS_CTL = 0;
-constexpr size_t WS_RSTDX = 1 * MiB, WS_RSTDM = 1 * MiB + 64 * 1024, WS_BIAS = 1 * MiB + 128 * 1024, WS_DEC = 1 * MiB + 512 * 1024;
-constexpr size_t WS_GLR = 2 * MiB, WS_MK = 2 * MiB + 512 * 1024, WS_MV = 2 * MiB + 768 * 1024, WS_LSE = 3 * MiB, WS_MEMB = 5 * MiB;
-constexpr size_t WS_WOUT = 8 * MiB, WS_WMEM = 16 * MiB, WS_WIN = 18 * MiB, WS_XB = 45 * MiB;
-constexpr size_t WS_DQ = 77 * MiB, WS_DK = 89 * MiB, WS_DV = 101 * MiB, WS_OP = 113 * MiB;
-constexpr size_t WS_GQ = 149 * MiB, WS_GK = 157 * MiB, WS_GV = 165 * MiB, WS_MQ = 181 * MiB, WS_SG = 185 * MiB, WS_MIXG = 217 * MiB;
-constexpr size_t WS_KV = 18 * MiB, WS_SN = 50 * MiB, WS_Y = 82 * MiB;
-
-__global__ void k_prep_rows(const float* __restrict__ x, bf16_t* __restrict__ xb, float* __restrict__ rstd, int nrows) {
-    const int wave = (blockIdx.x * blockDim.x + threadIdx.x) >> 6, lane = threadIdx.x & 63;
-    if (wave >= nrows) return;
-    const float* xr = x + (size_t)wave * DM;
-    float s = 0.f;
-    for (int i = lane; i < DM; i += 64) { float v = xr[i]; s += v * v; xb[(size_t)wave * DM + i] = (bf16_t)f2bf(v); }
-    for (int o = 32; o > 0; o >>= 1) s += __shfl_xor(s, o);
-    if (lane == 0) rstd[wave] = 1.0f / sqrtf(s / DM + EPS);
-}
-
-__global__ void __launch_bounds__(256) k_gemm_naive(const bf16_t* __restrict__ A, const float* __restrict__ B, const float* __restrict__ kw,
-                                                    const float* __restrict__ rs, int Mr, int N, int K, int mode, unsigned char* ws) {
-    __shared__ float As[16][64 + 1];
-    __shared__ float Bs[16][64 + 1];
-    const int tx = threadIdx.x & 15, ty = threadIdx.x >> 4;
-    const int m0 = blockIdx.y * 64, n0 = blockIdx.x * 64;
-    float acc[4][4] = {};
-    for (int k0 = 0; k0 < K; k0 += 16) {
-        for (int i = threadIdx.x; i < 64 * 16; i += 256) {
-            const int r = i >> 4, kk = i & 15;
-            As[kk][r] = bf2f(A[(size_t)(m0 + r) * K + k0 + kk]);
-        }
-        for (int i = threadIdx.x; i < 64 * 16; i += 256) {
-            const int kk = i >> 6, c = i & 63;
-            const int n = n0 + c;
-            float v = 0.f;
-            if (n < N) { v = B[(size_t)(k0 + kk) * N + n]; if (kw) v *= kw[k0 + kk]; v = bfround(v); }
-            Bs[kk][c] = v;
-        }
-        __syncthreads();
-#pragma unroll
-        for (int kk = 0; kk < 16; ++kk) {
-            float a[4], b[4];
-#pragma unroll
-            for (int i = 0; i < 4; ++i) { a[i] = As[kk][ty * 4 + i]; b[i] = Bs[kk][tx * 4 + i]; }
-#pragma unroll
-            for (int i = 0; i < 4; ++i)
-#pragma unroll
-                for (int j = 0; j < 4; ++j) acc[i][j] += a[i] * b[j];
-        }
-        __syncthreads();
-    }
-    for (int i = 0; i < 4; ++i) {
-        const int m = m0 + ty * 4 + i;
-        const float r = rs ? rs[m] : 1.f;
-        for (int j = 0; j < 4; ++j) {
-            const int n = n0 + tx * 4 + j;
-            if (n >= N) continue;
-            const float v = acc[i][j] * r;
-            if (mode == 0) {
-                if (n < C_DK) ((bf16_t*)(ws + WS_DQ))[(size_t)m * 768 + n] = (bf16_t)f2bf(v * 0.125f);
-                else if (n < C_DV) ((bf16_t*)(ws + WS_DK))[(size_t)m * 768 + (n - C_DK)] = (bf16_t)f2bf(v);
-                else if (n < C_GQ) ((bf16_t*)(ws + WS_DV))[(size_t)m * 768 + (n - C_DV)] = (bf16_t)f2bf(v);
-                else if (n < C_GK) ((bf16_t*)(ws + WS_GQ))[(size_t)m * 512 + (n - C_GQ)] = (bf16_t)f2bf(v * 0.08838834764831845f);
-                else if (n < C_GV) ((bf16_t*)(ws + WS_GK))[(size_t)m * 512 + (n - C_GK)] = (bf16_t)f2bf(v);
-                else if (n < C_LR) ((bf16_t*)(ws + WS_GV))[(size_t)m * 1024 + (n - C_GV)] = (bf16_t)f2bf(v);
-                else if (n < C_MQ) ((float*)(ws + WS_GLR))[(size_t)m * 16 + (n - C_LR)] = v;
-                else if (n < C_GATE) ((bf16_t*)(ws + WS_MQ))[(size_t)m * 256 + (n - C_MQ)] = (bf16_t)f2bf(v * 0.125f);
-                else ((bf16_t*)(ws + WS_SG))[(size_t)m * 2048 + (n - C_GATE)] = (bf16_t)f2bf(v / (1.f + __expf(-v)));
-            } else if (mode == 1) {
-                if (n < 256) ((bf16_t*)(ws + WS_MK))[(size_t)m * 256 + n] = (bf16_t)f2bf(v);
-                else ((bf16_t*)(ws + WS_MV))[(size_t)m * 256 + (n - 256)] = (bf16_t)f2bf(v);
-            } else {
-                ((float*)(ws + WS_Y))[(size_t)m * N + n] = v;
-            }
-        }
-    }
-}
+constexpr size_t WS_RSTDX = 1 * MiB, WS_RSTDM = 1 * MiB + 32 * 1024, WS_BIAS = 1 * MiB + 128 * 1024, WS_DEC = 1 * MiB + 512 * 1024;
+constexpr size_t WS_GLR = 2 * MiB, WS_MK = 2 * MiB + 512 * 1024, WS_MV = 2 * MiB + 768 * 1024, WS_LSE = 3 * MiB;
+constexpr size_t WS_WOUT = 8 * MiB, WS_WIN = 16 * MiB, WS_WMEM = 43 * MiB, WS_XB = 45 * MiB, WS_MEMB = 77 * MiB;
+constexpr size_t WS_DQ = 79 * MiB, WS_DK = 91 * MiB, WS_DV = 103 * MiB, WS_OP = 115 * MiB;
+constexpr size_t WS_GQ = 151 * MiB, WS_GK = 159 * MiB, WS_GV = 167 * MiB, WS_MQ = 183 * MiB, WS_SG = 187 * MiB, WS_MIXG = 219 * MiB;
+constexpr size_t WS_KV = 16 * MiB, WS_QT = 48 * MiB, WS_KT = 56 * MiB, WS_Y = 82 * MiB;
 
 __device__ __forceinline__ int t5_bucket(int dist) {
     if (dist < 16) return dist;
     const double v = log((double)dist / 16.0) / log(128.0) * 16.0;
     int large = 16 + (int)v;
     return large < 31 ? large : 31;
-}
-
-__global__ void k_bias_table(const float* __restrict__ rel_bias, float* __restrict__ T) {
-    const int i = blockIdx.x * blockDim.x + threadIdx.x;
-    if (i >= 3 * 12 * 132) return;
-    const int rel = i % 132, h = (i / 132) % 12, p = i / (132 * 12);
-    const int dil = p == 0 ? 1 : (p == 1 ? 4 : 16);
-    float v = 0.f;
-    if (rel <= 128) v = rel_bias[t5_bucket(rel * dil) * 12 + h];
-    T[i] = v;
-}
-
-__global__ void __launch_bounds__(256) k_dil_attn_naive(const bf16_t* __restrict__ DQ, const bf16_t* __restrict__ DK, const bf16_t* __restrict__ DV, const float* __restrict__ T,
-                                 bf16_t* __restrict__ OP, float* __restrict__ LSE) {
-    const int i = blockIdx.x * blockDim.x + threadIdx.x;
-    if (i >= M * 12 * 3) return;
-    const int h = i % 12, m = (i / 12) % M, p = i / (12 * M);
-    const int b = m / SEQ, t = m % SEQ;
-    const int dil = p == 0 ? 1 : (p == 1 ? 4 : 16);
-    float q[64];
-    for (int d = 0; d < 64; ++d) q[d] = bf2f(DQ[(size_t)m * 768 + h * 64 + d]);
-    float mx = -1e30f, l = 0.f, o[64];
-    for (int d = 0; d < 64; ++d) o[d] = 0.f;
-    for (int rel = 0; rel <= 128; ++rel) {
-        const int tk = t - rel * dil;
-        if (tk < 0) break;
-        const size_t km = (size_t)(b * SEQ + tk);
-        float s = 0.f;
-        for (int d = 0; d < 64; ++d) s += q[d] * bf2f(DK[km * 768 + h * 64 + d]);
-        s += T[(p * 12 + h) * 132 + rel];
-        const float mn = fmaxf(mx, s), a = __expf(mx - mn), pe = __expf(s - mn);
-        l = l * a + pe;
-        for (int d = 0; d < 64; ++d) o[d] = o[d] * a + pe * bf2f(DV[km * 768 + h * 64 + d]);
-        mx = mn;
-    }
-    const float inv = 1.f / l;
-    for (int d = 0; d < 64; ++d) OP[(size_t)p * M * 768 + (size_t)m * 768 + h * 64 + d] = (bf16_t)f2bf(o[d] * inv);
-    LSE[((size_t)p * M + m) * 12 + h] = mx + __logf(l);
-}
-
-__global__ void k_dil_combine(const bf16_t* __restrict__ OP, const float* __restrict__ LSE, const bf16_t* __restrict__ SG, bf16_t* __restrict__ MIXG) {
-    const int i = blockIdx.x * blockDim.x + threadIdx.x;
-    if (i >= M * 768) return;
-    const int c = i % 768, m = i / 768, h = c / 64;
-    float l0 = LSE[((size_t)0 * M + m) * 12 + h], l1 = LSE[((size_t)1 * M + m) * 12 + h], l2 = LSE[((size_t)2 * M + m) * 12 + h];
-    const float mx = fmaxf(l0, fmaxf(l1, l2));
-    const float w0 = __expf(l0 - mx), w1 = __expf(l1 - mx), w2 = __expf(l2 - mx);
-    const float o = (w0 * bf2f(OP[(size_t)m * 768 + c]) + w1 * bf2f(OP[(size_t)M * 768 + (size_t)m * 768 + c]) + w2 * bf2f(OP[(size_t)2 * M * 768 + (size_t)m * 768 + c])) / (w0 + w1 + w2);
-    MIXG[(size_t)m * 2048 + c] = (bf16_t)f2bf(o * bf2f(SG[(size_t)m * 2048 + c]));
-}
-
-__global__ void __launch_bounds__(256) k_mem_attn_naive(const bf16_t* __restrict__ MQ, const bf16_t* __restrict__ MK, const bf16_t* __restrict__ MV, const bf16_t* __restrict__ SG, bf16_t* __restrict__ MIXG) {
-    const int i = blockIdx.x * blockDim.x + threadIdx.x;
-    if (i >= M * 4) return;
-    const int h = i % 4, m = i / 4, b = m / SEQ;
-    float q[64];
-    for (int d = 0; d < 64; ++d) q[d] = bf2f(MQ[(size_t)m * 256 + h * 64 + d]);
-    float mx = -1e30f, l = 0.f, o[64];
-    for (int d = 0; d < 64; ++d) o[d] = 0.f;
-    for (int j = 0; j < MEML; ++j) {
-        const size_t km = (size_t)(b * MEML + j);
-        float s = 0.f;
-        for (int d = 0; d < 64; ++d) s += q[d] * bf2f(MK[km * 256 + h * 64 + d]);
-        const float mn = fmaxf(mx, s), a = __expf(mx - mn), pe = __expf(s - mn);
-        l = l * a + pe;
-        for (int d = 0; d < 64; ++d) o[d] = o[d] * a + pe * bf2f(MV[km * 256 + h * 64 + d]);
-        mx = mn;
-    }
-    const float inv = 1.f / l;
-    for (int d = 0; d < 64; ++d) { const int c = 1792 + h * 64 + d; MIXG[(size_t)m * 2048 + c] = (bf16_t)f2bf(o[d] * inv * bf2f(SG[(size_t)m * 2048 + c])); }
-}
-
-__global__ void __launch_bounds__(256) k_gla_naive(const bf16_t* __restrict__ GQ, const bf16_t* __restrict__ GK, const bf16_t* __restrict__ GV, const float* __restrict__ GLR,
-                                                   const float* __restrict__ w2, const float* __restrict__ bg, const float* __restrict__ gnw, const bf16_t* __restrict__ SG, bf16_t* __restrict__ MIXG) {
-    __shared__ float sq[128], sk[128], sa[128], red[4];
-    const int b = blockIdx.x / 4, h = blockIdx.x % 4, v = threadIdx.x;
-    float S[128];
-#pragma unroll
-    for (int c = 0; c < 128; ++c) S[c] = 0.f;
-    float wcol[16]; float bgc = 0.f;
-    if (v < 128) { for (int j = 0; j < 16; ++j) wcol[j] = w2[j * 512 + h * 128 + v]; bgc = bg[h * 128 + v]; }
-    const float gw = gnw[v];
-    for (int t = 0; t < SEQ; ++t) {
-        const size_t m = (size_t)b * SEQ + t;
-        if (v < 128) {
-            float z = bgc;
-            for (int j = 0; j < 16; ++j) z += GLR[m * 16 + j] * wcol[j];
-            const float ls = fminf(z, 0.f) - log1pf(__expf(-fabsf(z)));
-            sa[v] = __expf(ls * (1.f / 16.f));
-            sq[v] = bf2f(GQ[m * 512 + h * 128 + v]);
-            sk[v] = bf2f(GK[m * 512 + h * 128 + v]);
-        }
-        __syncthreads();
-        const float vv = bf2f(GV[m * 1024 + h * 256 + v]);
-        float o = 0.f;
-#pragma unroll
-        for (int c = 0; c < 128; ++c) { S[c] = sa[c] * S[c] + sk[c] * vv; o += sq[c] * S[c]; }
-        float s2 = o * o;
-        for (int of = 32; of > 0; of >>= 1) s2 += __shfl_xor(s2, of);
-        if ((v & 63) == 0) red[v >> 6] = s2;
-        __syncthreads();
-        const float tot = red[0] + red[1] + red[2] + red[3];
-        const float r = 1.f / sqrtf(tot / 256.f + EPS);
-        const int c = 768 + h * 256 + v;
-        MIXG[m * 2048 + c] = (bf16_t)f2bf(o * r * gw * bf2f(SG[m * 2048 + c]));
-    }
-}
-
-__global__ void k_final(const float* __restrict__ x, const float* __restrict__ Y, const float* __restrict__ w, float* __restrict__ out) {
-    const int wave = (blockIdx.x * blockDim.x + threadIdx.x) >> 6, lane = threadIdx.x & 63;
-    if (wave >= M) return;
-    const float* yr = Y + (size_t)wave * DM;
-    float s = 0.f;
-    for (int i = lane; i < DM; i += 64) { float v = yr[i]; s += v * v; }
-    for (int o = 32; o > 0; o >>= 1) s += __shfl_xor(s, o);
-    const float r = 1.0f / sqrtf(s / DM + EPS);
-    for (int i = lane; i < DM; i += 64) out[(size_t)wave * DM + i] = x[(size_t)wave * DM + i] + yr[i] * r * w[i];
 }
 
 namespace pg8 {
@@ -255,15 +69,16 @@
     __device__ __forceinline__ void operator()(const f32x4 (&acc)[2][2][4][2], const Unit& u, int wr, int wc, int fr, int fq) const {
         const int row0 = u.pm * BM + wr * 64 + fr; const int t = u.pn;
         bf16_t* base; int ldc, coff; float sc = 1.f; int act = 0;
-        if (t < 3)       { base = (bf16_t*)(ws + WS_DQ); ldc = 768;  coff = t * 256;        sc = 0.125f; }
+        if (t < 3)       { base = (bf16_t*)(ws + WS_DQ); ldc = 768;  coff = t * 256;        sc = 0.125f * 1.4426950408889634f; }
         else if (t < 6)  { base = (bf16_t*)(ws + WS_DK); ldc = 768;  coff = (t - 3) * 256; }
         else if (t < 9)  { base = (bf16_t*)(ws + WS_DV); ldc = 768;  coff = (t - 6) * 256; }
         else if (t < 11) { base = (bf16_t*)(ws + WS_GQ); ldc = 512;  coff = (t - 9) * 256;  sc = 0.08838834764831845f; }
         else if (t < 13) { base = (bf16_t*)(ws + WS_GK); ldc = 512;  coff = (t - 11) * 256; }
         else if (t < 17) { base = (bf16_t*)(ws + WS_GV); ldc = 1024; coff = (t - 13) * 256; }
-        else if (t == 17){ base = (bf16_t*)(ws + WS_MQ); ldc = 256;  coff = 0;              sc = 0.125f; }
+        else if (t == 17){ base = (bf16_t*)(ws + WS_MQ); ldc = 256;  coff = 0;              sc = 0.125f * 1.4426950408889634f; }
         else if (t < 26) { base = (bf16_t*)(ws + WS_SG); ldc = 2048; coff = (t - 18) * 256; act = 1; }
-        else             { base = nullptr; ldc = 16; coff = 0; act = 2; }
+        else if (t == 26){ base = nullptr; ldc = 16; coff = 0; act = 2; }
+        else             { base = (bf16_t*)(ws + (t == 27 ? WS_MK : WS_MV)) - (size_t)M * 256; ldc = 256; coff = 0; }
         if (act == 2) {
             if (wc == 0 && fq < 2) {
                 float* G = (float*)(ws + WS_GLR);
@@ -290,23 +105,6 @@
                     *(u32x4*)(rowp + bj * HALF) = w; } }
     }
 };
-struct EpiMemKV {
-    static constexpr bool PERM = true, AFTER_DRAIN = false;
-    unsigned char* ws; const float* rstd;
-    __device__ __forceinline__ void operator()(const f32x4 (&acc)[2][2][4][2], const Unit& u, int wr, int wc, int fr, int fq) const {
-        const int row0 = u.pm * BM + wr * 64 + fr;
-        bf16_t* base = (bf16_t*)(ws + (u.pn == 0 ? WS_MK : WS_MV));
-        const int col0 = wc * 32 + 8 * fq;
-#pragma unroll
-        for (int ai = 0; ai < 2; ++ai)
-#pragma unroll
-            for (int m = 0; m < 4; ++m) { const int r = row0 + ai * HALF + m * 16; const float rs = rstd[r]; bf16_t* rowp = base + (size_t)r * 256 + col0;
-#pragma unroll
-                for (int bj = 0; bj < 2; ++bj) { const f32x4 v0 = acc[ai][bj][m][0] * rs, v1 = acc[ai][bj][m][1] * rs;
-                    u32x4 w; w.x = cvt_pk_bf16(v0[0], v0[1]); w.y = cvt_pk_bf16(v0[2], v0[3]); w.z = cvt_pk_bf16(v1[0], v1[1]); w.w = cvt_pk_bf16(v1[2], v1[3]);
-                    *(u32x4*)(rowp + bj * HALF) = w; } }
-    }
-};
 struct EpiF32 {
     static constexpr bool PERM = false, AFTER_DRAIN = false;
     float* O; int ldc;
@@ -323,6 +121,19 @@
     }
 };
 
+
+struct ProjOrder {
+    StaticOrder so; int G, c;
+    __host__ __device__ void init(int G_, int c_) { so.init(M, 6912, G_, c_); G = G_; c = c_; }
+    __host__ __device__ bool next(int i, Unit& u) const {
+        const long L = (long)i * G + c;
+        if (L < so.nwg) return so.next(i, u);
+        const int e = (int)(L - so.nwg); if (e >= 4) return false;
+        u.pm = 32 + (e >> 1); u.pn = 27 + (e & 1); return true;
+    }
+    __device__ __forceinline__ void a_ready(const Unit&) const {}
+    __device__ __forceinline__ void done(const Unit&) const {}
+};
 template <class Epi, class Sched, bool ALIGN_EPI = false, bool SP2 = false>
 __device__ __forceinline__ void gemm_phase(PG8_LAS unsigned char* lds, const Gemm g, const Sched& S, const Epi& E) {
     const int tid = threadIdx.x, wid = __builtin_amdgcn_readfirstlane(tid >> 6), lane = tid & 63, wr = wid >> 2, wc = wid & 3, fr = lane & 15, fq = lane >> 4;
@@ -532,6 +343,12 @@
 #ifndef STEP
 #define STEP 3
 #endif
+#ifndef REP_PHASE
+#define REP_PHASE -1
+#endif
+#ifndef PREFIX_K
+#define PREFIX_K 0
+#endif
 #ifndef ONE_LAUNCH
 #define ONE_LAUNCH 1
 #endif
@@ -608,56 +425,48 @@
 constexpr float LOG2E = 1.4426950408889634f;
 
 template <int NT, bool DIL>
-__device__ __forceinline__ void attn_wave(const LAS unsigned char* Kt, const LAS unsigned char* Vt, int krow0, const bf16x8 (&qf)[4], const LAS float* Tb, int ksub0, int lane,
+__device__ __forceinline__ void attn_wave(const LAS unsigned char* Kt, const LAS unsigned char* Vt, int krow0, const bf16x8 (&qf)[4], const LAS float* Tb, int kt0, int lane,
                                           f32x16 (&o)[2], float& m_out, float& l_out) {
     const int q = lane & 31, h = lane >> 5;
+    f32x16 X[NT];
     float m = -1e30f;
-#pragma unroll 1
+    const LAS float* tb = Tb + (q - 4 * h);
+#pragma unroll
     for (int kt = 0; kt < NT; ++kt) {
-        f32x16 X = {};
-#pragma unroll
-        for (int d0 = 0; d0 < 4; ++d0) X = MFMA32(frag_row(Kt, KPITCH, krow0 + 32 * kt, 32 * d0, lane), qf[d0], X);
-        float tm = -1e30f;
-#pragma unroll
-        for (int r = 0; r < 16; ++r) {
-            float s = X[r];
-            if (DIL) { const int key = crow(r, h); const int dist = 128 - 32 * kt + q - key; const bool ok = (dist >= 0) && (dist <= 128) && (ksub0 + 32 * kt + key >= 0);
-                const int di = dist < 0 ? 0 : (dist > 128 ? 128 : dist); s = ok ? s + Tb[di] : -1e30f; }
-            tm = fmaxf(tm, s);
+        X[kt] = (f32x16){};
+        if (!DIL || kt >= kt0) {
+#pragma unroll
+            for (int d0 = 0; d0 < 4; ++d0) X[kt] = MFMA32(frag_row(Kt, KPITCH, krow0 + 32 * kt, 32 * d0, lane), qf[d0], X[kt]);
+#pragma unroll
+            for (int r = 0; r < 16; ++r) {
+                if (DIL) X[kt][r] += tb[128 - 32 * kt - (r & 3) - 8 * (r >> 2)];
+                m = fmaxf(m, X[kt][r]);
+            }
         }
-        m = fmaxf(m, tm);
     }
     m = fmaxf(m, __shfl_xor(m, 32));
     float l = 0.f; o[0] = (f32x16){}; o[1] = (f32x16){};
-    const float mb = m * LOG2E;
-#pragma unroll 1
+#pragma unroll
     for (int kt = 0; kt < NT; ++kt) {
-        f32x16 X = {};
-#pragma unroll
-        for (int d0 = 0; d0 < 4; ++d0) X = MFMA32(frag_row(Kt, KPITCH, krow0 + 32 * kt, 32 * d0, lane), qf[d0], X);
-#pragma unroll
-        for (int r = 0; r < 16; ++r) {
-            float s = X[r]; bool ok = true;
-            if (DIL) { const int key = crow(r, h); const int dist = 128 - 32 * kt + q - key; ok = (dist >= 0) && (dist <= 128) && (ksub0 + 32 * kt + key >= 0);
-                const int di = dist < 0 ? 0 : (dist > 128 ? 128 : dist); s = s + Tb[di]; }
-            const float p = ok ? __builtin_amdgcn_exp2f(s * LOG2E - mb) : 0.f;
-            l += p; X[r] = p;
+        if (!DIL || kt >= kt0) {
+#pragma unroll
+            for (int r = 0; r < 16; ++r) { const float p = __builtin_amdgcn_exp2f(X[kt][r] - m); l += p; X[kt][r] = p; }
+#pragma unroll
+            for (int s2 = 0; s2 < 2; ++s2) { const bf16x8 pf = acc_frag(X[kt], s2);
+#pragma unroll
+                for (int db = 0; db < 2; ++db) o[db] = MFMA32(frag_tr(Vt, VPITCH, krow0 + 32 * kt + 16 * s2 + 4 * h, 8, 32 * db, lane), pf, o[db]); }
         }
-#pragma unroll
-        for (int s2 = 0; s2 < 2; ++s2) { const bf16x8 pf = acc_frag(X, s2);
-#pragma unroll
-            for (int db = 0; db < 2; ++db) o[db] = MFMA32(frag_tr(Vt, VPITCH, krow0 + 32 * kt + 16 * s2 + 4 * h, 8, 32 * db, lane), pf, o[db]); }
     }
     l += __shfl_xor(l, 32);
     m_out = m; l_out = l;
 }
 
-template <class RowFn>
-__device__ __forceinline__ void stage_kv(LAS unsigned char* Kt, LAS unsigned char* Vt, const bf16_t* gK, const bf16_t* gV, int gpitch, int nrows, int tid, RowFn grow) {
-    for (int i = tid; i < nrows * 8; i += NWAVES * 64) { const int row = i >> 3, ch = i & 7; const long g = grow(row);
-        v4u kv = {0u, 0u, 0u, 0u}, vv = {0u, 0u, 0u, 0u};
-        if (g >= 0) { kv = *(const GAS v4u*)(gK + (size_t)g * gpitch + ch * 8); vv = *(const GAS v4u*)(gV + (size_t)g * gpitch + ch * 8); }
-        *(LAS v4u*)(Kt + row * KPITCH + ch * 16) = kv; *(LAS v4u*)(Vt + row * VPITCH + ch * 16) = vv; }
+template <int PITCH, class RowFn>
+__device__ __forceinline__ void stage_rows(LAS unsigned char* T, const bf16_t* g, int gpitch, int nrows, int tid, RowFn grow) {
+    for (int i = tid; i < nrows * 8; i += NWAVES * 64) { const int row = i >> 3, ch = i & 7; const long gr = grow(row);
+        v4u kv = {0u, 0u, 0u, 0u};
+        if (gr >= 0) kv = *(const GAS v4u*)(g + (size_t)gr * gpitch + ch * 8);
+        *(LAS v4u*)(T + row * PITCH + ch * 16) = kv; }
 }
 
 constexpr int ATT_K_OFF = 0, ATT_V_OFF = 384 * KPITCH, ATT_T_OFF = ATT_V_OFF + 384 * VPITCH;
@@ -670,8 +479,10 @@
     LAS unsigned char* Kt = F.lds + ATT_K_OFF; LAS unsigned char* Vt = F.lds + ATT_V_OFF; LAS float* Tb = (LAS float*)(F.lds + ATT_T_OFF);
     const bf16_t* gQ = (const bf16_t*)(ws + WS_DQ) + hd * 64; const bf16_t* gK = (const bf16_t*)(ws + WS_DK) + hd * 64; const bf16_t* gV = (const bf16_t*)(ws + WS_DV) + hd * 64;
     const long rowb = (long)b * SEQ;
-    stage_kv(Kt, Vt, gK, gV, 768, 384, F.tid, [&](int row) -> long { const int ls = l0 - 128 + row; return ls < 0 ? -1L : rowb + (long)ls * dil + cls; });
-    if (F.tid < 132) Tb[F.tid] = ((const float*)(ws + WS_BIAS))[(p * 12 + hd) * 132 + F.tid];
+    auto grow = [&](int row) -> long { const int ls = l0 - 128 + row; return ls < 0 ? -1L : rowb + (long)ls * dil + cls; };
+    stage_rows<KPITCH>(Kt, gK, 768, 384, F.tid, grow);
+    stage_rows<VPITCH>(Vt, gV, 768, 384, F.tid, grow);
+    if (F.tid < 192) { const int d = F.tid - 32; Tb[F.tid] = (d >= 0 && d <= 128) ? ((const float*)(ws + WS_BIAS))[(p * 12 + hd) * 132 + d] * LOG2E : -1e30f; }
     const int q = F.lane & 31, h = F.lane >> 5;
     const int qsub0 = l0 + 32 * F.wave;
     const long mrow = rowb + (long)(qsub0 + q) * dil + cls;
@@ -680,7 +491,8 @@
     for (int d0 = 0; d0 < 4; ++d0) qf[d0] = *(const GAS bf16x8*)(gQ + (size_t)mrow * 768 + 16 * d0 + 8 * h);
     __syncthreads();
     f32x16 o[2]; float m, l;
-    attn_wave<5, true>(Kt, Vt, 32 * F.wave, qf, Tb, qsub0 - 128, F.lane, o, m, l);
+    const int kt0 = (blk == 0 && F.wave < 4) ? 4 - F.wave : 0;
+    attn_wave<5, true>(Kt, Vt, 32 * F.wave, qf, Tb + 32, kt0, F.lane, o, m, l);
     const float inv = 1.f / l;
     bf16_t* O = (bf16_t*)(ws + WS_OP) + (size_t)p * M * 768 + (size_t)mrow * 768 + hd * 64;
 #pragma unroll
@@ -688,7 +500,7 @@
 #pragma unroll
         for (int g = 0; g < 4; ++g) { const unsigned w0 = cvtpk(o[db][4 * g] * inv, o[db][4 * g + 1] * inv), w1 = cvtpk(o[db][4 * g + 2] * inv, o[db][4 * g + 3] * inv);
             *(GAS unsigned long long*)(O + 32 * db + 8 * g + 4 * h) = (unsigned long long)w0 | ((unsigned long long)w1 << 32); }
-    if (h == 0) ((float*)(ws + WS_LSE))[((size_t)p * M + mrow) * 12 + hd] = m + __logf(l);
+    if (h == 0) ((float*)(ws + WS_LSE))[((size_t)p * M + mrow) * 12 + hd] = (m + __builtin_amdgcn_logf(l)) * 0.6931471805599453f;
     __syncthreads();
 }
 
@@ -696,7 +508,9 @@
     const int blk = u & 15, hm = (u >> 4) & 3, b = u >> 6;
     LAS unsigned char* Kt = F.lds + ATT_K_OFF; LAS unsigned char* Vt = F.lds + ATT_V_OFF;
     const bf16_t* gQ = (const bf16_t*)(ws + WS_MQ) + hm * 64; const bf16_t* gK = (const bf16_t*)(ws + WS_MK) + hm * 64; const bf16_t* gV = (const bf16_t*)(ws + WS_MV) + hm * 64;
-    stage_kv(Kt, Vt, gK, gV, 256, 256, F.tid, [&](int row) -> long { return (long)b * MEML + row; });
+    auto grow = [&](int row) -> long { return (long)b * MEML + row; };
+    stage_rows<KPITCH>(Kt, gK, 256, 256, F.tid, grow);
+    stage_rows<VPITCH>(Vt, gV, 256, 256, F.tid, grow);
     const int q = F.lane & 31, h = F.lane >> 5;
     const long mrow = (long)b * SEQ + blk * 256 + 32 * F.wave + q;
     bf16x8 qf[4];
@@ -726,52 +540,64 @@
     LAS float* GS = (LAS float*)(F.lds + 4096);
     LAS unsigned char* KS = F.lds + 8192;
     LAS unsigned char* VT = F.lds + 8192 + 64 * GKS_PITCH;
-    bf16_t* GQ = (bf16_t*)(ws + WS_GQ); bf16_t* GK = (bf16_t*)(ws + WS_GK); const bf16_t* GV = (const bf16_t*)(ws + WS_GV);
+    LAS unsigned char* LT = F.lds + 8192;
+    const bf16_t* GQ = (const bf16_t*)(ws + WS_GQ); const bf16_t* GK = (const bf16_t*)(ws + WS_GK); const bf16_t* GV = (const bf16_t*)(ws + WS_GV);
+    bf16_t* QTg = (bf16_t*)(ws + WS_QT); bf16_t* KTg = (bf16_t*)(ws + WS_KT);
+    const int c2 = F.lane, tg = F.wave;
+    unsigned qk[8], kk[8];
+#pragma unroll
+    for (int tt = 0; tt < 8; ++tt) { const size_t gi = (m0 + 8 * tg + tt) * 512 + hg * 128 + 2 * c2; qk[tt] = *(const GAS unsigned*)(GQ + gi); kk[tt] = *(const GAS unsigned*)(GK + gi); }
     if (F.tid < 256) *(LAS f32x4*)(GL + 4 * F.tid) = *(const GAS f32x4*)((const float*)(ws + WS_GLR) + m0 * 16 + 4 * F.tid);
     for (int i = F.tid; i < 64 * 32; i += NWAVES * 64) { const int row = i >> 5, ch = i & 31;
         *(LAS v4u*)(VT + row * GV_PITCH + ch * 16) = *(const GAS v4u*)(GV + (m0 + row) * 1024 + hg * 256 + ch * 8); }
-    const int c = F.tid & 127, tg = F.tid >> 7;
-    float wc[16];
-#pragma unroll
-    for (int jj = 0; jj < 16; ++jj) wc[jj] = w2[jj * 512 + hg * 128 + c];
-    const float bgc = bg[hg * 128 + c];
-    __syncthreads();
-    float bl[16]; float cum = 0.f;
-#pragma unroll
-    for (int tt = 0; tt < 16; ++tt) { const int t = tg * 16 + tt; float z = bgc;
-#pragma unroll
-        for (int j4 = 0; j4 < 4; ++j4) { const f32x4 g = *(const LAS f32x4*)(GL + t * 16 + 4 * j4); z += g[0] * wc[4 * j4] + g[1] * wc[4 * j4 + 1] + g[2] * wc[4 * j4 + 2] + g[3] * wc[4 * j4 + 3]; }
-        const float ls = fminf(z, 0.f) - log1pf(__expf(-fabsf(z)));
-        cum += ls * (1.f / 16.f); bl[tt] = cum; }
-    GS[tg * 128 + c] = cum;
-    __syncthreads();
-    float off = 0.f, blast = 0.f;
-#pragma unroll
-    for (int g = 0; g < 4; ++g) { const float s = GS[g * 128 + c]; blast += s; if (g < tg) off += s; }
-#pragma unroll
-    for (int tt = 0; tt < 16; ++tt) { const int t = tg * 16 + tt; const float bt = off + bl[tt]; const size_t gi = (m0 + t) * 512 + hg * 128 + c;
-        const float qv = bf2f(GQ[gi]), kv = bf2f(GK[gi]);
-        GQ[gi] = (bf16_t)f2bf(qv * __expf(bt)); GK[gi] = (bf16_t)f2bf(kv * __expf(-bt));
-        *(LAS bf16_t*)(KS + t * GKS_PITCH + c * 2) = (bf16_t)f2bf(kv * __expf(blast - bt)); }
-    if (tg == 0) ((float*)(ws + WS_DEC))[(size_t)u * 128 + c] = __expf(blast);
+    float w0[16], w1[16];
+#pragma unroll
+    for (int jj = 0; jj < 16; ++jj) { typedef float f2 __attribute__((ext_vector_type(2))); const f2 w = *(const GAS f2*)(w2 + jj * 512 + hg * 128 + 2 * c2); w0[jj] = w[0]; w1[jj] = w[1]; }
+    const float bg0 = bg[hg * 128 + 2 * c2], bg1 = bg[hg * 128 + 2 * c2 + 1];
+    __syncthreads();
+    float b0[8], b1[8]; float cum0 = 0.f, cum1 = 0.f;
+#pragma unroll
+    for (int tt = 0; tt < 8; ++tt) { const int t = tg * 8 + tt; float z0 = bg0, z1 = bg1;
+#pragma unroll
+        for (int j4 = 0; j4 < 4; ++j4) { const f32x4 g = *(const LAS f32x4*)(GL + t * 16 + 4 * j4);
+#pragma unroll
+            for (int e = 0; e < 4; ++e) { z0 += g[e] * w0[4 * j4 + e]; z1 += g[e] * w1[4 * j4 + e]; } }
+        const float ls0 = fminf(z0, 0.f) - log1pf(__expf(-fabsf(z0))), ls1 = fminf(z1, 0.f) - log1pf(__expf(-fabsf(z1)));
+        cum0 += ls0 * (1.f / 16.f); cum1 += ls1 * (1.f / 16.f); b0[tt] = cum0; b1[tt] = cum1; }
+    { typedef float f2 __attribute__((ext_vector_type(2))); *(LAS f2*)(GS + tg * 128 + 2 * c2) = (f2){cum0, cum1}; }
+    __syncthreads();
+    float off0 = 0.f, off1 = 0.f, bl0 = 0.f, bl1 = 0.f;
+#pragma unroll
+    for (int g = 0; g < 8; ++g) { typedef float f2 __attribute__((ext_vector_type(2))); const f2 sgv = *(const LAS f2*)(GS + g * 128 + 2 * c2); bl0 += sgv[0]; bl1 += sgv[1]; if (g < tg) { off0 += sgv[0]; off1 += sgv[1]; } }
+#pragma unroll
+    for (int tt = 0; tt < 8; ++tt) { const int t = tg * 8 + tt; const float bt0 = off0 + b0[tt], bt1 = off1 + b1[tt]; const size_t gi = (m0 + t) * 512 + hg * 128 + 2 * c2;
+        const float q0 = bf2f((unsigned short)qk[tt]), q1 = bf2f((unsigned short)(qk[tt] >> 16)), k0 = bf2f((unsigned short)kk[tt]), k1 = bf2f((unsigned short)(kk[tt] >> 16));
+        *(GAS unsigned*)(QTg + gi) = pk2(q0 * __expf(bt0), q1 * __expf(bt1));
+        *(GAS unsigned*)(KTg + gi) = pk2(k0 * __expf(-bt0), k1 * __expf(-bt1));
+        *(LAS unsigned*)(KS + t * GKS_PITCH + c2 * 4) = pk2(k0 * __expf(bl0 - bt0), k1 * __expf(bl1 - bt1)); }
+    if (tg == 0) { typedef float f2 __attribute__((ext_vector_type(2))); *(GAS f2*)((float*)(ws + WS_DEC) + (size_t)u * 128 + 2 * c2) = (f2){__expf(bl0), __expf(bl1)}; }
     __syncthreads();
     const int h = F.lane >> 5;
     f32x16 acc[4] = {};
 #pragma unroll
-    for (int s = 0; s < 4; ++s) { const bf16x8 a = frag_tr(VT, GV_PITCH, 16 * s + 8 * h, 4, 32 * F.wave, F.lane);
-#pragma unroll
-        for (int cb = 0; cb < 4; ++cb) acc[cb] = MFMA32(a, frag_tr(KS, GKS_PITCH, 16 * s + 8 * h, 4, 32 * cb, F.lane), acc[cb]); }
+    for (int s = 0; s < 4; ++s) { const bf16x8 bv = frag_tr(VT, GV_PITCH, 16 * s + 8 * h, 4, 32 * F.wave, F.lane);
+#pragma unroll
+        for (int cb = 0; cb < 4; ++cb) acc[cb] = MFMA32(frag_tr(KS, GKS_PITCH, 16 * s + 8 * h, 4, 32 * cb, F.lane), bv, acc[cb]); }
+    __syncthreads();
+    { const int v = 32 * F.wave + (F.lane & 31);
+#pragma unroll
+      for (int cb = 0; cb < 4; ++cb)
+#pragma unroll
+        for (int g = 0; g < 4; ++g) { const unsigned lo = cvtpk(acc[cb][4 * g], acc[cb][4 * g + 1]), hi2 = cvtpk(acc[cb][4 * g + 2], acc[cb][4 * g + 3]);
+            *(LAS unsigned long long*)(LT + v * 272 + (32 * cb + 8 * g + 4 * h) * 2) = (unsigned long long)lo | ((unsigned long long)hi2 << 32); } }
+    __syncthreads();
     bf16_t* KV = (bf16_t*)(ws + WS_KV) + (size_t)u * 256 * 128;
-#pragma unroll
-    for (int cb = 0; cb < 4; ++cb)
-#pragma unroll
-        for (int r = 0; r < 16; ++r) KV[(size_t)(32 * F.wave + crow(r, h)) * 128 + 32 * cb + (F.lane & 31)] = (bf16_t)f2bf(acc[cb][r]);
+    for (int i = F.tid; i < 256 * 16; i += NWAVES * 64) { const int row = i >> 4, ch = i & 15; *(GAS v4u*)(KV + (size_t)row * 128 + ch * 8) = *(const LAS v4u*)(LT + row * 272 + ch * 16); }
     __syncthreads();
 }
 __device__ __forceinline__ void gla_scan_item(unsigned char* ws, int i) {
     const int c8 = i & 15, v = (i >> 4) & 255, bh = i >> 12;
-    const bf16_t* KV = (const bf16_t*)(ws + WS_KV) + ((size_t)bh * 64 * 256 + v) * 128 + 8 * c8;
-    bf16_t* SN = (bf16_t*)(ws + WS_SN) + ((size_t)bh * 64 * 256 + v) * 128 + 8 * c8;
+    bf16_t* KV = (bf16_t*)(ws + WS_KV) + ((size_t)bh * 64 * 256 + v) * 128 + 8 * c8;
     const float* DEC = (const float*)(ws + WS_DEC) + (size_t)bh * 64 * 128 + 8 * c8;
     float S[8] = {};
 #pragma unroll 4
@@ -783,7 +609,7 @@
         S[4] = d1[0] * S[4] + bf2f((unsigned short)kv.z); S[5] = d1[1] * S[5] + bf2f((unsigned short)(kv.z >> 16));
         S[6] = d1[2] * S[6] + bf2f((unsigned short)kv.w); S[7] = d1[3] * S[7] + bf2f((unsigned short)(kv.w >> 16));
         v4u o; o.x = pk2(S[0], S[1]); o.y = pk2(S[2], S[3]); o.z = pk2(S[4], S[5]); o.w = pk2(S[6], S[7]);
-        *(GAS v4u*)(SN + (size_t)(n + 1) * 256 * 128) = o;
+        *(GAS v4u*)(KV + (size_t)n * 256 * 128) = o;
     }
 }
 __device__ __forceinline__ void gla_c_unit(Frame& F, unsigned char* ws, const float* __restrict__ gnw, int u) {
@@ -792,7 +618,7 @@
     LAS unsigned char* QT = F.lds; LAS unsigned char* KT = F.lds + 64 * GQT_PITCH; LAS unsigned char* VT = F.lds + 128 * GQT_PITCH;
     LAS float* RED = (LAS float*)(F.lds + 128 * GQT_PITCH + 64 * GV_PITCH);
     LAS unsigned char* OT = F.lds;
-    const bf16_t* GQ = (const bf16_t*)(ws + WS_GQ); const bf16_t* GK = (const bf16_t*)(ws + WS_GK); const bf16_t* GV = (const bf16_t*)(ws + WS_GV);
+    const bf16_t* GQ = (const bf16_t*)(ws + WS_QT); const bf16_t* GK = (const bf16_t*)(ws + WS_KT); const bf16_t* GV = (const bf16_t*)(ws + WS_GV);
     for (int i = F.tid; i < 64 * 16; i += NWAVES * 64) { const int row = i >> 4, ch = i & 15; const size_t gi = (m0 + row) * 512 + hg * 128 + ch * 8;
         *(LAS v4u*)(QT + row * GQT_PITCH + ch * 16) = *(const GAS v4u*)(GQ + gi); *(LAS v4u*)(KT + row * GQT_PITCH + ch * 16) = *(const GAS v4u*)(GK + gi); }
     for (int i = F.tid; i < 64 * 32; i += NWAVES * 64) { const int row = i >> 5, ch = i & 31;
@@ -810,7 +636,7 @@
         }
     }
     f32x16 o[2] = {};
-    const bf16_t* SN = (const bf16_t*)(ws + WS_SN) + (size_t)u * 256 * 128;
+    const bf16_t* SN = (const bf16_t*)(ws + WS_KV) + (size_t)(u - 1) * 256 * 128;
 #pragma unroll
     for (int vb = 0; vb < 2; ++vb) { const int V = 2 * vs + vb;
 #pragma unroll
@@ -908,6 +734,69 @@
           T[i] = rel <= 128 ? rel_bias[t5_bucket(rel * dil) * 12 + h] : 0.f; } }
 }
 
+__device__ __forceinline__ void run_phases(Frame& F, const Args& args, const XcdBarrier& bar, const int lo, const int hi) {
+    unsigned char* ws = args.ws;
+#define IN(k) (lo <= (k) && (k) < hi)
+#define NREP(k) ((k) == REP_PHASE ? 3 : 1)
+#define BOTH(k) (IN(k) && IN((k) + 1))
+    if (IN(0)) { for (int rep = 0; rep < NREP(0); ++rep) p0_prologue(F, args); if (BOTH(0)) xcd_barrier(bar); }
+    if (IN(1)) {
+#define GEMM1_BLOCK \
+        { pg8::Gemm g{(const pg8::bf16_t*)(ws + WS_XB), (const pg8::bf16_t*)(ws + WS_WIN), M + 512, 6912 + 512, DM}; pg8::ProjOrder S; S.init(F.G, (int)blockIdx.x); \
+          pg8::EpiProj E{ws, (const float*)(ws + WS_RSTDX)}; \
+          pg8::gemm_phase<pg8::EpiProj, pg8::ProjOrder, PG8_ALIGN, PG8_SP2>(F.lds + RING_OFF, g, S, E); }
+        GEMM1_BLOCK
+#if REP_PHASE == 1
+        GEMM1_BLOCK
+        GEMM1_BLOCK
+#endif
+        if (BOTH(1)) xcd_barrier(bar);
+    }
+    if (IN(2)) {
+        for (int rep = 0; rep < NREP(2); ++rep) for (int u = F.vcu; u < N_DIL_UNITS; u += F.G) dil_attn_unit(F, ws, u);
+        for (int rep = 0; rep < NREP(7); ++rep) for (int u = F.vcu; u < N_MEM_UNITS; u += F.G) mem_attn_unit(F, ws, u);
+#if STEP >= 2
+        for (int rep = 0; rep < NREP(8); ++rep) for (int u = F.vcu; u < N_GLA_UNITS; u += F.G) gla_a_unit(F, ws, args.in[5], args.in[6], u);
+#endif
+        if (BOTH(2)) xcd_barrier(bar);
+    }
+    if (IN(3)) {
+        for (int rep = 0; rep < NREP(3); ++rep) {
+        if (F.tid < 128) { for (int i = F.vcu * 128 + F.tid; i < 8 * 256 * 16; i += F.G * 128) gla_scan_item(ws, i); }
+#if STEP >= 3
+        else { for (int i = F.vcu * 384 + (F.tid - 128); i < M * 96; i += F.G * 384) dil_combine_item(ws, i); }
+#endif
+        }
+        if (BOTH(3)) xcd_barrier(bar);
+    }
+    if (IN(4)) {
+        for (int rep = 0; rep < NREP(4); ++rep) for (int u = F.vcu; u < N_GLA_UNITS; u += F.G) gla_c_unit(F, ws, args.in[7], u);
+        if (BOTH(4)) { xcd_barrier(bar);
+#if REP_PHASE == 9
+            xcd_barrier(bar); xcd_barrier(bar); xcd_barrier(bar); xcd_barrier(bar);
+#endif
+        }
+    }
+    if (IN(5)) {
+#define GEMM2_BLOCK { \
+        pg8::Gemm g{(const pg8::bf16_t*)(ws + WS_MIXG), (const pg8::bf16_t*)(ws + WS_WOUT), M, DM, D_MIX}; pg8::StaticOrder S; S.init(M, DM, F.G, (int)blockIdx.x); \
+        pg8::EpiF32 E{(float*)(ws + WS_Y), DM}; \
+        pg8::gemm_phase<pg8::EpiF32, pg8::StaticOrder, PG8_ALIGN, PG8_SP2>(F.lds + RING_OFF, g, S, E); }
+        GEMM2_BLOCK
+#if REP_PHASE == 5
+        GEMM2_BLOCK
+        GEMM2_BLOCK
+#endif
+        if (BOTH(5)) xcd_barrier(bar);
+    }
+    if (IN(6)) {
+        const int gw = F.vcu * NWAVES + F.wave, NGW = F.G * NWAVES;
+        for (int rep = 0; rep < NREP(6); ++rep) for (int m = gw; m < M; m += NGW) final_row(args.in[0] + (size_t)m * DM, (const float*)(ws + WS_Y) + (size_t)m * DM, args.in[11], args.out + (size_t)m * DM, F.lane);
+    }
+#undef IN
+#undef BOTH
+}
+
 __global__ void __launch_bounds__(NWAVES * 64, 2) fwd(Args args) {
     __shared__ __attribute__((aligned(16))) unsigned char lds_raw[LDS_BYTES];
     Frame F;
@@ -920,52 +809,13 @@
     for (int u = F.tid; u < (LDS_BYTES - RING_BYTES) / 4; u += NWAVES * 64) ((LAS unsigned*)(F.lds + RING_BYTES))[u] = 0u;
     __syncthreads();
     const int lo = args.ph_lo, hi = args.ph_hi;
-    const bool multi = (hi - lo) > 1;
+    const bool multi = (hi - lo) > 1 || PREFIX_K > 0;
     XcdBarrier bar; bar.bar = (unsigned*)(ctl + CW_BAR); bar.x = 0; bar.st = nullptr;
     if (multi) bar = xcd_barrier_post((unsigned*)(ctl + CW_BAR), F.MISC + 8);
-#define IN(k) (lo <= (k) && (k) < hi)
-#define BOTH(k) (IN(k) && IN((k) + 1))
-    if (IN(0)) { p0_prologue(F, args); if (BOTH(0)) xcd_barrier(bar); }
-    if (IN(1)) {
-        { pg8::Gemm g{(const pg8::bf16_t*)(ws + WS_XB), (const pg8::bf16_t*)(ws + WS_WIN), M, 6912, DM}; pg8::StaticOrder S; S.init(M, 6912, F.G, (int)blockIdx.x);
-          pg8::EpiProj E{ws, (const float*)(ws + WS_RSTDX)};
-          pg8::gemm_phase<pg8::EpiProj, pg8::StaticOrder, PG8_ALIGN, PG8_SP2>(F.lds + RING_OFF, g, S, E); }
-        { pg8::Gemm g{(const pg8::bf16_t*)(ws + WS_MEMB), (const pg8::bf16_t*)(ws + WS_WMEM), 512, 512, DM}; pg8::StaticOrder S; S.init(512, 512, F.G, (int)blockIdx.x);
-          pg8::EpiMemKV E{ws, (const float*)(ws + WS_RSTDM)};
-          pg8::gemm_phase<pg8::EpiMemKV, pg8::StaticOrder, PG8_ALIGN, PG8_SP2>(F.lds + RING_OFF, g, S, E); }
-        if (BOTH(1)) xcd_barrier(bar);
-    }
-    if (IN(2)) {
-        for (int u = F.vcu; u < N_DIL_UNITS; u += F.G) dil_attn_unit(F, ws, u);
-        for (int u = F.vcu; u < N_MEM_UNITS; u += F.G) mem_attn_unit(F, ws, u);
-#if STEP >= 2
-        for (int u = F.vcu; u < N_GLA_UNITS; u += F.G) gla_a_unit(F, ws, args.in[5], args.in[6], u);
-#endif
-        if (BOTH(2)) xcd_barrier(bar);
-    }
-    if (IN(3)) {
-        if (F.tid < 128) { for (int i = F.vcu * 128 + F.tid; i < 8 * 256 * 16; i += F.G * 128) gla_scan_item(ws, i); }
-#if STEP >= 3
-        else { for (int i = F.vcu * 384 + (F.tid - 128); i < M * 96; i += F.G * 384) dil_combine_item(ws, i); }
-#endif
-        if (BOTH(3)) xcd_barrier(bar);
-    }
-    if (IN(4)) {
-        for (int u = F.vcu; u < N_GLA_UNITS; u += F.G) gla_c_unit(F, ws, args.in[7], u);
-        if (BOTH(4)) xcd_barrier(bar);
-    }
-    if (IN(5)) {
-        pg8::Gemm g{(const pg8::bf16_t*)(ws + WS_MIXG), (const pg8::bf16_t*)(ws + WS_WOUT), M, DM, D_MIX}; pg8::StaticOrder S; S.init(M, DM, F.G, (int)blockIdx.x);
-        pg8::EpiF32 E{(float*)(ws + WS_Y), DM};
-        pg8::gemm_phase<pg8::EpiF32, pg8::StaticOrder, PG8_ALIGN, PG8_SP2>(F.lds + RING_OFF, g, S, E);
-        if (BOTH(5)) xcd_barrier(bar);
-    }
-    if (IN(6)) {
-        const int gw = F.vcu * NWAVES + F.wave, NGW = F.G * NWAVES;
-        for (int m = gw; m < M; m += NGW) final_row(args.in[0] + (size_t)m * DM, (const float*)(ws + WS_Y) + (size_t)m * DM, args.in[11], args.out + (size_t)m * DM, F.lane);
-    }
-#undef IN
-#undef BOTH
+#if PREFIX_K > 0
+    run_phases(F, args, bar, 0, PREFIX_K); xcd_barrier(bar);
+#endif
+    run_phases(F, args, bar, lo, hi);
 }
 
 extern "C" void kernel_launch(void* const* d_in, const int* in_sizes, int n_in, void* d_out, int out_size, void* d_ws, size_t ws_size, hipStream_t stream) {
```

Result: faster. 562.5 us (-10.0%).
